# Performance work log

Hardware: AMD Instinct MI355X
Metric: run time of the kernel (lower is better)

## Reference

```python
"""Hybrid bidirectional encoder layer (parallel gated MLA + dilated sliding-window attention, ConvFFN channel mixer,
RMSNorm pre-norm with adaLN conditioning), applied with shared weights to two request groups.

Inputs:  x_prompt (BATCH, SEQ, D_MODEL), x_sample (DEC_BATCH, DEC_SEQ, D_MODEL),
         c_prompt (BATCH, D_MODEL), c_sample (DEC_BATCH, D_MODEL), weights (per-layer ones stacked on a leading DEPTH axis).
Outputs: (y_prompt (BATCH, SEQ, D_MODEL), y_sample (DEC_BATCH, DEC_SEQ, D_MODEL)).
"""
import jax, jax.numpy as jnp
from jax import lax
import numpy as np

D_MODEL = 1024
BATCH = 8
SEQ = 2048
DEPTH = 1
DEC_BATCH = 4
DEC_SEQ = 8192

MLA_HEADS = 16
QK_NOPE = 64
QK_ROPE = 32
V_DIM = 64
Q_LORA = 384
KV_LORA = 256
ROPE_THETA = 10000.0
DIL_CONFIGS = ((128, 1), (512, 4), (2048, 16))
DIL_HEADS_PER_GROUP = 4
DIL_HEADS = DIL_HEADS_PER_GROUP * len(DIL_CONFIGS)
DIL_HEAD_DIM = 64
D_FF = 2816
CONV_WIDTH = 3
Q_BLOCK = 128
EPS = 1e-6
IN_SPLITS = (Q_LORA, KV_LORA, QK_ROPE, 3 * DIL_HEADS * DIL_HEAD_DIM, D_MODEL, D_MODEL)
IN_COLS = Q_LORA + KV_LORA + QK_ROPE + 3 * DIL_HEADS * DIL_HEAD_DIM + 2 * D_MODEL


def rmsnorm(x, g):
    xf = x.astype(jnp.float32)
    y = xf * lax.rsqrt(jnp.mean(xf * xf, axis=-1, keepdims=True) + EPS)
    return (y * g.astype(jnp.float32)).astype(x.dtype)


def rope_cos_sin(seq_len):
    inv = ROPE_THETA ** (-jnp.arange(0, QK_ROPE, 2, dtype=jnp.float32) / QK_ROPE)
    ang = jnp.arange(seq_len, dtype=jnp.float32)[:, None] * inv[None, :]
    return jnp.cos(ang), jnp.sin(ang)


def apply_rope(x, cos, sin):
    cos = cos.astype(x.dtype)
    sin = sin.astype(x.dtype)
    x1, x2 = jnp.split(x, 2, axis=-1)
    return jnp.concatenate([x1 * cos - x2 * sin, x1 * sin + x2 * cos], axis=-1)


def mla_attention(q_nope, q_rope, k_nope, k_rope, v):
    B, S, H, _ = q_nope.shape
    nb = S // Q_BLOCK
    scale = (QK_NOPE + QK_ROPE) ** -0.5
    qn = q_nope.reshape(B, nb, Q_BLOCK, H, QK_NOPE).transpose(1, 0, 2, 3, 4)
    qr = q_rope.reshape(B, nb, Q_BLOCK, H, QK_ROPE).transpose(1, 0, 2, 3, 4)

    def block(args):
        qn_b, qr_b = args
        s = (jnp.einsum('bqhd,bkhd->bhqk', qn_b, k_nope)
             + jnp.einsum('bqhr,bkr->bhqk', qr_b, k_rope)).astype(jnp.float32) * scale
        p = jax.nn.softmax(s, axis=-1)
        return jnp.einsum('bhqk,bkhd->bqhd', p.astype(v.dtype), v)

    o = lax.map(block, (qn, qr))
    return o.transpose(1, 0, 2, 3, 4).reshape(B, S, H * V_DIM)


def dilated_group_attention(q, k, v, slopes, window, dilation):
    B, S, Hg, dh = q.shape
    n_side = (window // 2) // dilation
    pad = n_side * dilation
    offsets = jnp.arange(-n_side, n_side + 1) * dilation
    kp = jnp.pad(k, ((0, 0), (pad, pad), (0, 0), (0, 0)))
    vp = jnp.pad(v, ((0, 0), (pad, pad), (0, 0), (0, 0)))
    alibi = -slopes[:, None] * jnp.abs(offsets).astype(jnp.float32)[None, :]
    scale = dh ** -0.5
    nb = S // Q_BLOCK
    qb = q.reshape(B, nb, Q_BLOCK, Hg, dh).transpose(1, 0, 2, 3, 4)
    starts = jnp.arange(nb) * Q_BLOCK

    def block(args):
        q_b, t0 = args
        pos = t0 + jnp.arange(Q_BLOCK)[:, None] + offsets[None, :]
        valid = (pos >= 0) & (pos < S)
        idx = pos + pad
        k_g = jnp.take(kp, idx, axis=1)
        v_g = jnp.take(vp, idx, axis=1)
        s = jnp.einsum('bqhd,bqjhd->bhqj', q_b, k_g).astype(jnp.float32) * scale + alibi[None, :, None, :]
        s = jnp.where(valid[None, None], s, -jnp.inf)
        lse = jax.nn.logsumexp(s, axis=-1)
        p = jnp.exp(s - lse[..., None])
        o = jnp.einsum('bhqj,bqjhd->bqhd', p.astype(v.dtype), v_g)
        return o, lse.transpose(0, 2, 1)

    o, lse = lax.map(block, (qb, starts))
    o = o.transpose(1, 0, 2, 3, 4).reshape(B, S, Hg, dh)
    lse = lse.transpose(1, 0, 2, 3).reshape(B, S, Hg)
    return o, lse


def dwconv_centered(u, w, b):
    S = u.shape[1]
    half = CONV_WIDTH // 2
    up = jnp.pad(u, ((0, 0), (half, half), (0, 0)))
    out = b
    for j in range(CONV_WIDTH):
        out = out + up[:, j:j + S] * w[j]
    return out


def encoder_layer(x, c, ada_w, ada_b, norm1_g, w_in, q_norm_g, kv_norm_g, w_uq, w_ukv,
                  p_a, p_b, w_out, norm2_g, w_up, conv_w, conv_b, w_down):
    B, S, D = x.shape
    mod = jnp.einsum('bd,de->be', jax.nn.silu(c), ada_w) + ada_b
    sh1, sc1, gt1, sh2, sc2, gt2 = jnp.split(mod, 6, axis=-1)

    h = rmsnorm(x, norm1_g) * (1 + sc1[:, None]) + sh1[:, None]
    z = jnp.einsum('bsd,de->bse', h, w_in)
    cuts = list(np.cumsum(IN_SPLITS)[:-1])
    c_q, c_kv, k_r, qkv_d, gate_a, gate_b = jnp.split(z, cuts, axis=-1)

    q = jnp.einsum('bsr,re->bse', rmsnorm(c_q, q_norm_g), w_uq).reshape(B, S, MLA_HEADS, QK_NOPE + QK_ROPE)
    q_nope, q_rope = q[..., :QK_NOPE], q[..., QK_NOPE:]
    kv = jnp.einsum('bsr,re->bse', rmsnorm(c_kv, kv_norm_g), w_ukv).reshape(B, S, MLA_HEADS, QK_NOPE + V_DIM)
    k_nope, v_a = kv[..., :QK_NOPE], kv[..., QK_NOPE:]
    cos, sin = rope_cos_sin(S)
    q_rope = apply_rope(q_rope, cos[:, None, :], sin[:, None, :])
    k_rope = apply_rope(k_r, cos, sin)
    o_a = mla_attention(q_nope, q_rope, k_nope, k_rope, v_a)

    qkv = qkv_d.reshape(B, S, 3, DIL_HEADS, DIL_HEAD_DIM)
    slopes = 2.0 ** (-8.0 * jnp.arange(1, DIL_HEADS + 1, dtype=jnp.float32) / DIL_HEADS)
    outs, lses = [], []
    for g, (window, dilation) in enumerate(DIL_CONFIGS):
        hs = slice(g * DIL_HEADS_PER_GROUP, (g + 1) * DIL_HEADS_PER_GROUP)
        o_g, lse_g = dilated_group_attention(qkv[:, :, 0, hs], qkv[:, :, 1, hs], qkv[:, :, 2, hs],
                                             slopes[hs], window, dilation)
        outs.append(o_g)
        lses.append(lse_g)
    wts = jax.nn.softmax(jnp.stack(lses, axis=0), axis=0)
    o_b = jnp.sum(wts[..., None].astype(x.dtype) * jnp.stack(outs, axis=0), axis=0)
    o_b = o_b.reshape(B, S, DIL_HEADS_PER_GROUP * DIL_HEAD_DIM)

    g_a = jax.nn.sigmoid(gate_a.astype(jnp.float32)).astype(x.dtype)
    g_b = jax.nn.sigmoid(gate_b.astype(jnp.float32)).astype(x.dtype)
    merged = g_a * jnp.einsum('bse,ed->bsd', o_a, p_a) + g_b * jnp.einsum('bse,ed->bsd', o_b, p_b)
    x = x + gt1[:, None] * jnp.einsum('bsd,de->bse', merged, w_out)

    h2 = rmsnorm(x, norm2_g) * (1 + sc2[:, None]) + sh2[:, None]
    up = jnp.einsum('bsd,df->bsf', h2, w_up)
    u, gv = jnp.split(up, 2, axis=-1)
    u = dwconv_centered(u, conv_w, conv_b)
    ff = jnp.einsum('bsf,fd->bsd', jax.nn.gelu(u) * gv, w_down)
    x = x + gt2[:, None] * ff
    return x


def setup_inputs(seed: int = 0) -> dict:
    key = jax.random.key(seed)
    ks = jax.random.split(key, 24)
    f32 = jnp.float32

    def nrm(k, shape, fan_in):
        return jax.random.normal(k, shape, f32) * (fan_in ** -0.5)

    def gain(k, shape):
        return 1.0 + 0.05 * jax.random.normal(k, shape, f32)

    L = DEPTH
    return {
        'x_prompt': jax.random.normal(ks[0], (BATCH, SEQ, D_MODEL), f32),
        'x_sample': jax.random.normal(ks[1], (DEC_BATCH, DEC_SEQ, D_MODEL), f32),
        'c_prompt': jax.random.normal(ks[2], (BATCH, D_MODEL), f32),
        'c_sample': jax.random.normal(ks[3], (DEC_BATCH, D_MODEL), f32),
        'ada_w': nrm(ks[4], (L, D_MODEL, 6 * D_MODEL), D_MODEL),
        'ada_b': 0.02 * jax.random.normal(ks[5], (L, 6 * D_MODEL), f32),
        'norm1_g': gain(ks[6], (L, D_MODEL)),
        'w_in': nrm(ks[7], (L, D_MODEL, IN_COLS), D_MODEL),
        'q_norm_g': gain(ks[8], (L, Q_LORA)),
        'kv_norm_g': gain(ks[9], (L, KV_LORA)),
        'w_uq': nrm(ks[10], (L, Q_LORA, MLA_HEADS * (QK_NOPE + QK_ROPE)), Q_LORA),
        'w_ukv': nrm(ks[11], (L, KV_LORA, MLA_HEADS * (QK_NOPE + V_DIM)), KV_LORA),
        'p_a': nrm(ks[12], (L, MLA_HEADS * V_DIM, D_MODEL), MLA_HEADS * V_DIM),
        'p_b': nrm(ks[13], (L, DIL_HEADS_PER_GROUP * DIL_HEAD_DIM, D_MODEL), DIL_HEADS_PER_GROUP * DIL_HEAD_DIM),
        'w_out': nrm(ks[14], (L, D_MODEL, D_MODEL), D_MODEL),
        'norm2_g': gain(ks[15], (L, D_MODEL)),
        'w_up': nrm(ks[16], (L, D_MODEL, 2 * D_FF), D_MODEL),
        'conv_w': nrm(ks[17], (L, CONV_WIDTH, D_FF), CONV_WIDTH),
        'conv_b': 0.02 * jax.random.normal(ks[18], (L, D_FF), f32),
        'w_down': nrm(ks[19], (L, D_FF, D_MODEL), D_FF),
        'normf_g': gain(ks[20], (D_MODEL,)),
    }


def reference(x_prompt, x_sample, c_prompt, c_sample, ada_w, ada_b, norm1_g, w_in, q_norm_g, kv_norm_g,
              w_uq, w_ukv, p_a, p_b, w_out, norm2_g, w_up, conv_w, conv_b, w_down, normf_g):
    def trunk(x, c):
        for l in range(DEPTH):
            x = encoder_layer(x, c, ada_w[l], ada_b[l], norm1_g[l], w_in[l], q_norm_g[l], kv_norm_g[l],
                              w_uq[l], w_ukv[l], p_a[l], p_b[l], w_out[l], norm2_g[l], w_up[l],
                              conv_w[l], conv_b[l], w_down[l])
        return rmsnorm(x, normf_g)

    y_prompt = trunk(x_prompt, c_prompt)
    y_sample = trunk(x_sample, c_sample)
    return (y_prompt, y_sample)
```

## Files before the change

kernel.hip:

```cpp
#include <hip/hip_runtime.h>
#include <hip/hip_cooperative_groups.h>
#include <cstdio>
#include <cstdint>
namespace cg = cooperative_groups;

#ifndef MEGA
#define MEGA 1
#endif

#define LAS __attribute__((address_space(3)))
typedef unsigned short bf16_t;
typedef short bf16x8 __attribute__((ext_vector_type(8)));
typedef short s16x4 __attribute__((ext_vector_type(4)));
typedef float f32x2 __attribute__((ext_vector_type(2)));
typedef float f32x4 __attribute__((ext_vector_type(4)));
typedef float f32x16 __attribute__((ext_vector_type(16)));
typedef unsigned u32x2 __attribute__((ext_vector_type(2)));
typedef unsigned u32x4 __attribute__((ext_vector_type(4)));

constexpr int D = 1024, CH = 16384, NCHUNK = 3, ZLD = 5120, NUP = 5632, DFF = 2816;

constexpr float EPS = 1e-6f, LOG2E = 1.4426950408889634f, LN2 = 0.6931471805599453f;
constexpr float QSCALE = 0.10206207261596577f * LOG2E;
constexpr float DSCALE = 0.125f * LOG2E;

constexpr size_t MiB = 1u << 20;
constexpr size_t WS_WIN = 2 * MiB, WS_WUQ = 12 * MiB, WS_WUKV = 14 * MiB, WS_PA = 15 * MiB, WS_PB = 17 * MiB, WS_WOUT = 18 * MiB,
                 WS_WUP = 20 * MiB, WS_WDOWN = 31 * MiB;
constexpr size_t WS_MOD = 37 * MiB, WS_ROPE = 38 * MiB  , WS_RSTD = 39 * MiB + 512 * 1024;
constexpr size_t WS_H = 40 * MiB, WS_Z = 72 * MiB, WS_Q = 232 * MiB, WS_KF = 280 * MiB, WS_V = 328 * MiB, WS_OA = 360 * MiB, WS_OB = 392 * MiB,
                 WS_OG = 400 * MiB, WS_LSE = 448 * MiB, WS_T = 232 * MiB, WS_MERGED = 296 * MiB, WS_UP = 72 * MiB, WS_ACT = 248 * MiB, WS_END = 449 * MiB;

constexpr int LDS_BYTES = 147456;

__device__ __forceinline__ unsigned cvt_pk_bf16(float lo, float hi) { unsigned r; asm volatile("v_cvt_pk_bf16_f32 %0, %1, %2" : "=v"(r) : "v"(lo), "v"(hi)); return r; }
__device__ __forceinline__ float bf2f(unsigned short b) { return __uint_as_float((unsigned)b << 16); }
__device__ __forceinline__ float bflo(unsigned w) { return __uint_as_float(w << 16); }
__device__ __forceinline__ float bfhi(unsigned w) { return __uint_as_float(w & 0xffff0000u); }
__device__ __forceinline__ float wave_sum(float v) {
#pragma unroll
    for (int o = 1; o < 64; o <<= 1) v += __shfl_xor(v, o);
    return v;
}
__device__ __forceinline__ float swap_max(float m) { auto rr = __builtin_amdgcn_permlane32_swap(__float_as_uint(m), __float_as_uint(m), false, false); return fmaxf(__uint_as_float(rr[0]), __uint_as_float(rr[1])); }
__device__ __forceinline__ float swap_add(float m) { auto rr = __builtin_amdgcn_permlane32_swap(__float_as_uint(m), __float_as_uint(m), false, false); return __uint_as_float(rr[0]) + __uint_as_float(rr[1]); }
__device__ __forceinline__ s16x4 vtr(LAS const unsigned char* p) { return __builtin_bit_cast(s16x4, __builtin_amdgcn_ds_read_tr16_b64_v4i16((LAS s16x4*)p)); }
__device__ __forceinline__ float sigmoidf_(float x) { return __builtin_amdgcn_rcpf(1.0f + __builtin_amdgcn_exp2f(-x * LOG2E)); }

struct ChunkP { const float* x; float* out; int S, Sshift, nseq, seqbase; };

namespace pg8 {
constexpr int BM = 256, BK = 64, HALF = 128, HTB = HALF * BK * 2, STAGE_BYTES = 8 * HTB, NXCD = 8, WGM = 8;
__host__ __device__ __forceinline__ int lds_byte(int r, int c) { const int st = (r >> 4) * 2 + (c >> 5), rr = r & 15, cc = c & 31, ob = rr * 64 + cc * 2; return st * 1024 + (ob ^ (((ob >> 9) & 1) << 5)); }
__host__ __device__ __forceinline__ void stage_rc(int b, int& R, int& C) { const int st = b / 1024, sb = b % 1024, swz = sb ^ (((sb >> 9) & 1) << 5); R = (st >> 1) * 16 + swz / 64; C = (st & 1) * 32 + (swz % 64) / 2; }
__host__ __device__ __forceinline__ int perm32(int rho) { const int n = rho >> 4, i = rho & 15; return 8 * (i >> 2) + 4 * n + (i & 3); }
struct Unit { int pm, pn; };
struct Gemm { const bf16_t* A; const bf16_t* Bt; int M, N, K, lda; };
struct StaticOrder {
    int nM, nN, nwg, G, c;
    __device__ void init(int M, int N, int G_, int c_) { nM = M / BM; nN = N / BM; nwg = nM * nN; G = G_; c = c_; }
    __device__ bool next(int i, Unit& u) const {
        const long L = (long)i * G + c; if (L >= nwg) return false;
        int wgid = (int)L; { const int q = nwg / NXCD, r = nwg % NXCD, xcd = wgid % NXCD, off = wgid / NXCD; wgid = (xcd < r ? xcd * (q + 1) : r * (q + 1) + (xcd - r) * q) + off; }
        const int nig = WGM * nN, gid = wgid / nig, fm = gid * WGM, gsz = (nM - fm) < WGM ? (nM - fm) : WGM;
        u.pm = fm + ((wgid % nig) % gsz); u.pn = (wgid % nig) / gsz; return true;
    }
};

template <class Epi, class Sched>
__device__ __forceinline__ void gemm_phase(LAS unsigned char* lds, const Gemm g, const Sched& S, const Epi& E, int tid_in) {
    int tid_ = tid_in; asm volatile("" : "+v"(tid_));
    const int tid = tid_, wid = __builtin_amdgcn_readfirstlane(tid >> 6), lane = tid & 63, wr = wid >> 2, wc = wid & 3, fr = lane & 15, fq = lane >> 4;
    const int K = g.K, nt = K / BK, lda = g.lda;
    unsigned voffA[2], voffB[2];
#pragma unroll
    for (int i = 0; i < 2; ++i) { int R, C; stage_rc(tid * 16 + i * 8192, R, C); const int Rb = (R & ~31) + perm32(R & 31);
        voffA[i] = (unsigned)(R * lda + C) * 2u; voffB[i] = (unsigned)(Rb * K + C) * 2u; }
    const size_t kstep = (size_t)(BK * 2);
    const size_t hstepA = (size_t)HALF * lda * 2, hstepB = (size_t)HALF * K * 2;
    const size_t tstepA = 2 * hstepA, tstepB = 2 * hstepB;
    const unsigned ldsw = (unsigned)wid * 1024u;
    const int aoff = lds_byte(wr * 64 + fr, fq * 8), boff = lds_byte(wc * 32 + fr, fq * 8);
#define PG8_SA(b, h) (((b) * 2 + (h)) * HTB)
#define PG8_SB(b, h) ((4 + (b) * 2 + (h)) * HTB)
#define PG8_STAGE(bufoff, gbase, voff) do { _Pragma("unroll") for (int _i = 0; _i < 2; ++_i) \
        __builtin_amdgcn_global_load_lds((const unsigned*)((const char*)(gbase) + (voff)[_i]), (LAS unsigned*)(lds + (bufoff) + ldsw + _i * 8192), 16, 0, 0); } while (0)
#define PG8_LDA(dst, b, h) do { _Pragma("unroll") for (int m = 0; m < 4; ++m) _Pragma("unroll") for (int k = 0; k < 2; ++k) dst[m][k] = *(const LAS bf16x8*)(lds + PG8_SA(b, h) + aoff + m * 2048 + k * 1024); } while (0)
#define PG8_LDB(dst, b, h) do { _Pragma("unroll") for (int n = 0; n < 2; ++n) _Pragma("unroll") for (int k = 0; k < 2; ++k) dst[n][k] = *(const LAS bf16x8*)(lds + PG8_SB(b, h) + boff + n * 2048 + k * 1024); } while (0)
#define PG8_MMA(ai, bj, At, Bt) do { __builtin_amdgcn_s_setprio(1); _Pragma("unroll") for (int m = 0; m < 4; ++m) _Pragma("unroll") for (int n = 0; n < 2; ++n) _Pragma("unroll") for (int k = 0; k < 2; ++k) \
        acc[ai][bj][m][n] = __builtin_amdgcn_mfma_f32_16x16x32_bf16(Bt[n][k], At[m][k], acc[ai][bj][m][n], 0, 0, 0); __builtin_amdgcn_s_setprio(0); } while (0)
#define PG8_WAIT_V(n) asm volatile("s_waitcnt vmcnt(" #n ")" ::: "memory")
#define PG8_WAIT_L(n) asm volatile("s_waitcnt lgkmcnt(" #n ")" ::: "memory")
#define PG8_BAR __builtin_amdgcn_s_barrier()
#define PG8_SCHED __builtin_amdgcn_sched_barrier(0)
    Unit cur, nxt; int ui = 0;
    if (!S.next(0, cur)) return;
    f32x4 acc[2][2][4][2];
#pragma unroll
    for (int a = 0; a < 2; ++a)
#pragma unroll
        for (int b = 0; b < 2; ++b)
#pragma unroll
            for (int m = 0; m < 4; ++m)
#pragma unroll
                for (int n = 0; n < 2; ++n) acc[a][b][m][n] = (f32x4){0.f, 0.f, 0.f, 0.f};
    bf16x8 At[4][2], B0[2][2], B1[2][2];
    const char* cA = (const char*)g.A + (size_t)cur.pm * tstepA; const char* cB = (const char*)g.Bt + (size_t)cur.pn * tstepB;
    PG8_STAGE(PG8_SB(0, 0), cB, voffB); PG8_STAGE(PG8_SB(0, 1), cB + hstepB, voffB); PG8_STAGE(PG8_SA(0, 0), cA, voffA); PG8_STAGE(PG8_SA(0, 1), cA + hstepA, voffA);
    if (wr == 1) PG8_BAR;
    PG8_WAIT_V(2); PG8_BAR;
    PG8_STAGE(PG8_SB(1, 0), cB + kstep, voffB); PG8_STAGE(PG8_SA(1, 0), cA + kstep, voffA); PG8_STAGE(PG8_SB(1, 1), cB + hstepB + kstep, voffB);
    PG8_WAIT_V(6); PG8_BAR;
    for (;;) {
        const bool has_next = S.next(ui + 1, nxt);
        const char* nA = has_next ? (const char*)g.A + (size_t)nxt.pm * tstepA : cA; const char* nB = has_next ? (const char*)g.Bt + (size_t)nxt.pn * tstepB : cB;
        for (int t = 0; t < nt; t += 2) {
            const bool last = (t == nt - 2);
            const char* a1 = cA + (size_t)(t + 1) * kstep;
            const char* a2 = last ? nA : cA + (size_t)(t + 2) * kstep; const char* b2 = last ? nB : cB + (size_t)(t + 2) * kstep;
            const char* a3 = a2 + kstep; const char* b3 = b2 + kstep;
            PG8_LDB(B0, 0, 0); PG8_LDB(B1, 0, 1); PG8_SCHED; PG8_LDA(At, 0, 0); PG8_STAGE(PG8_SA(1, 1), a1 + hstepA, voffA);
            PG8_WAIT_V(8); PG8_WAIT_L(0); PG8_BAR; PG8_MMA(0, 0, At, B0); PG8_MMA(0, 1, At, B1); PG8_BAR; PG8_SCHED;
            PG8_LDA(At, 0, 1); PG8_STAGE(PG8_SB(0, 0), b2, voffB); PG8_STAGE(PG8_SB(0, 1), b2 + hstepB, voffB); PG8_STAGE(PG8_SA(0, 0), a2, voffA);
            PG8_WAIT_V(8); PG8_WAIT_L(0); PG8_BAR; PG8_MMA(1, 0, At, B0); PG8_MMA(1, 1, At, B1); PG8_BAR; PG8_SCHED;
            PG8_LDB(B0, 1, 0); PG8_LDB(B1, 1, 1); PG8_SCHED; PG8_LDA(At, 1, 0); PG8_STAGE(PG8_SA(0, 1), a2 + hstepA, voffA);
            PG8_WAIT_V(8); PG8_WAIT_L(0); PG8_BAR; PG8_MMA(0, 0, At, B0); PG8_MMA(0, 1, At, B1); PG8_BAR; PG8_SCHED;
            PG8_LDA(At, 1, 1); PG8_STAGE(PG8_SB(1, 0), b3, voffB); PG8_STAGE(PG8_SB(1, 1), b3 + hstepB, voffB); PG8_STAGE(PG8_SA(1, 0), a3, voffA);
            PG8_WAIT_V(8); PG8_WAIT_L(0); PG8_BAR; PG8_MMA(1, 0, At, B0); PG8_MMA(1, 1, At, B1); PG8_BAR; PG8_SCHED;
        }
        if (wr == 0) PG8_BAR;
        E(acc, cur, wr, wc, fr, fq);
        if (!has_next) break;
#pragma unroll
        for (int a = 0; a < 2; ++a)
#pragma unroll
            for (int b = 0; b < 2; ++b)
#pragma unroll
                for (int m = 0; m < 4; ++m)
#pragma unroll
                    for (int n = 0; n < 2; ++n) acc[a][b][m][n] = (f32x4){0.f, 0.f, 0.f, 0.f};
        cur = nxt; cA = nA; cB = nB; ++ui;
        if (wr == 1) PG8_BAR;
    }
    PG8_WAIT_V(0);
    PG8_BAR;
#undef PG8_SA
#undef PG8_SB
#undef PG8_STAGE
#undef PG8_LDA
#undef PG8_LDB
#undef PG8_MMA
#undef PG8_WAIT_V
#undef PG8_WAIT_L
#undef PG8_BAR
#undef PG8_SCHED
}

#define EPI_ARGS const f32x4 (&acc)[2][2][4][2], const Unit& u, int wr, int wc, int fr, int fq
__device__ __forceinline__ u32x4 pack8(f32x4 v0, f32x4 v1) { u32x4 w; w.x = cvt_pk_bf16(v0[0], v0[1]); w.y = cvt_pk_bf16(v0[2], v0[3]); w.z = cvt_pk_bf16(v1[0], v1[1]); w.w = cvt_pk_bf16(v1[2], v1[3]); return w; }

struct EpiStore {
    bf16_t* O; int ldc; int sig_pn;
    __device__ __forceinline__ void operator()(EPI_ARGS) const {
        const int row0 = u.pm * BM + wr * 64 + fr, col0 = u.pn * BM + wc * 32 + 8 * fq; const bool sig = u.pn >= sig_pn;
#pragma unroll
        for (int ai = 0; ai < 2; ++ai)
#pragma unroll
            for (int m = 0; m < 4; ++m) { bf16_t* rowp = O + (size_t)(row0 + ai * HALF + m * 16) * ldc + col0;
#pragma unroll
                for (int bj = 0; bj < 2; ++bj) { f32x4 v0 = acc[ai][bj][m][0], v1 = acc[ai][bj][m][1];
                    if (sig) {
#pragma unroll
                        for (int e = 0; e < 4; ++e) { v0[e] = sigmoidf_(v0[e]); v1[e] = sigmoidf_(v1[e]); } }
                    *(u32x4*)(rowp + bj * HALF) = pack8(v0, v1); } }
    }
};
struct EpiQ {
    bf16_t* Q; const float* rstd; const float* rope; int S, Sshift;
    __device__ __forceinline__ void operator()(EPI_ARGS) const {
        const int row0 = u.pm * BM + wr * 64 + fr;
#pragma unroll
        for (int ai = 0; ai < 2; ++ai)
#pragma unroll
            for (int m = 0; m < 4; ++m) { const int row = row0 + ai * HALF + m * 16; const int seq = row >> Sshift, pos = row & (S - 1);
                const float sc = rstd[2 * row] * QSCALE;
#pragma unroll
                for (int bj = 0; bj < 2; ++bj) { const int g32 = 8 * u.pn + 4 * bj + wc; const int head = g32 / 3, gl = g32 - 3 * head;
                    f32x4 v0 = acc[ai][bj][m][0] * sc, v1 = acc[ai][bj][m][1] * sc;
                    if (gl == 2) { const f32x4 cs = *(const f32x4*)(rope + (size_t)pos * 16 + 4 * fq), sn = *(const f32x4*)(rope + 131072 + (size_t)pos * 16 + 4 * fq);
                        f32x4 w0, w1;
                        w0[0] = v0[0] * cs[0] - v0[1] * sn[0]; w0[1] = v0[0] * sn[0] + v0[1] * cs[0];
                        w0[2] = v0[2] * cs[1] - v0[3] * sn[1]; w0[3] = v0[2] * sn[1] + v0[3] * cs[1];
                        w1[0] = v1[0] * cs[2] - v1[1] * sn[2]; w1[1] = v1[0] * sn[2] + v1[1] * cs[2];
                        w1[2] = v1[2] * cs[3] - v1[3] * sn[3]; w1[3] = v1[2] * sn[3] + v1[3] * cs[3];
                        v0 = w0; v1 = w1; }
                    *(u32x4*)(Q + ((size_t)((seq * 16 + head) << Sshift) + pos) * 96 + gl * 32 + 8 * fq) = pack8(v0, v1); }
                asm volatile("" ::: "memory"); }
    }
};
struct EpiKV {
    bf16_t* KF; bf16_t* V; const float* rstd; int S, Sshift;
    __device__ __forceinline__ void operator()(EPI_ARGS) const {
        const int row0 = u.pm * BM + wr * 64 + fr; const bool isv = u.pn >= 4;
#pragma unroll
        for (int ai = 0; ai < 2; ++ai)
#pragma unroll
            for (int m = 0; m < 4; ++m) { const int row = row0 + ai * HALF + m * 16; const int seq = row >> Sshift, pos = row & (S - 1);
                const float sc = rstd[2 * row + 1];
#pragma unroll
                for (int bj = 0; bj < 2; ++bj) { const int col = (u.pn & 3) * BM + bj * HALF + wc * 32 + 8 * fq; const int head = col >> 6, d = col & 63;
                    const f32x4 v0 = acc[ai][bj][m][0] * sc, v1 = acc[ai][bj][m][1] * sc; const size_t tok = (size_t)((seq * 16 + head) << Sshift) + pos;
                    bf16_t* p = isv ? V + tok * 64 + d : KF + tok * 96 + d;
                    *(u32x4*)p = pack8(v0, v1); }
                asm volatile("" ::: "memory"); }
    }
};
struct EpiGateA {
    float* T; const bf16_t* Z;
    __device__ __forceinline__ void operator()(EPI_ARGS) const {
        const int row0 = u.pm * BM + wr * 64 + fr, col0 = u.pn * BM + wc * 32 + 8 * fq;
#pragma unroll
        for (int ai = 0; ai < 2; ++ai)
#pragma unroll
            for (int m = 0; m < 4; ++m) { const int row = row0 + ai * HALF + m * 16;
#pragma unroll
                for (int bj = 0; bj < 2; ++bj) { const int col = col0 + bj * HALF; const u32x4 gw = *(const u32x4*)(Z + (size_t)row * ZLD + 3072 + col);
                    f32x4 v0 = acc[ai][bj][m][0], v1 = acc[ai][bj][m][1];
                    v0[0] *= bflo(gw.x); v0[1] *= bfhi(gw.x); v0[2] *= bflo(gw.y); v0[3] *= bfhi(gw.y); v1[0] *= bflo(gw.z); v1[1] *= bfhi(gw.z); v1[2] *= bflo(gw.w); v1[3] *= bfhi(gw.w);
                    float* tp = T + (size_t)row * D + col; *(f32x4*)tp = v0; *(f32x4*)(tp + 4) = v1; }
                asm volatile("" ::: "memory"); }
    }
};
struct EpiGateB {
    const float* T; const bf16_t* Z; bf16_t* O;
    __device__ __forceinline__ void operator()(EPI_ARGS) const {
        const int row0 = u.pm * BM + wr * 64 + fr, col0 = u.pn * BM + wc * 32 + 8 * fq;
#pragma unroll
        for (int ai = 0; ai < 2; ++ai)
#pragma unroll
            for (int m = 0; m < 4; ++m) { const int row = row0 + ai * HALF + m * 16;
#pragma unroll
                for (int bj = 0; bj < 2; ++bj) { const int col = col0 + bj * HALF; const u32x4 gw = *(const u32x4*)(Z + (size_t)row * ZLD + 4096 + col);
                    const float* tp = T + (size_t)row * D + col; f32x4 v0 = *(const f32x4*)tp, v1 = *(const f32x4*)(tp + 4);
                    const f32x4 a0 = acc[ai][bj][m][0], a1 = acc[ai][bj][m][1];
                    v0[0] += a0[0] * bflo(gw.x); v0[1] += a0[1] * bfhi(gw.x); v0[2] += a0[2] * bflo(gw.y); v0[3] += a0[3] * bfhi(gw.y);
                    v1[0] += a1[0] * bflo(gw.z); v1[1] += a1[1] * bfhi(gw.z); v1[2] += a1[2] * bflo(gw.w); v1[3] += a1[3] * bfhi(gw.w);
                    *(u32x4*)(O + (size_t)row * D + col) = pack8(v0, v1); }
                asm volatile("" ::: "memory"); }
    }
};
struct EpiResid {
    const float* base; float* out; const float* mod; int goff, Sshift, seqbase;
    __device__ __forceinline__ void operator()(EPI_ARGS) const {
        const int row0 = u.pm * BM + wr * 64 + fr, col0 = u.pn * BM + wc * 32 + 8 * fq;
        const float* gt = mod + (size_t)(seqbase + ((u.pm * BM) >> Sshift)) * 6144 + goff + col0;
        f32x4 g[2][2];
#pragma unroll
        for (int bj = 0; bj < 2; ++bj) { g[bj][0] = *(const f32x4*)(gt + bj * HALF); g[bj][1] = *(const f32x4*)(gt + bj * HALF + 4); }
#pragma unroll
        for (int ai = 0; ai < 2; ++ai)
#pragma unroll
            for (int m = 0; m < 4; ++m) { const size_t off = (size_t)(row0 + ai * HALF + m * 16) * D + col0;
#pragma unroll
                for (int bj = 0; bj < 2; ++bj) { const f32x4 b0 = *(const f32x4*)(base + off + bj * HALF), b1 = *(const f32x4*)(base + off + bj * HALF + 4);
                    *(f32x4*)(out + off + bj * HALF) = b0 + g[bj][0] * acc[ai][bj][m][0]; *(f32x4*)(out + off + bj * HALF + 4) = b1 + g[bj][1] * acc[ai][bj][m][1]; }
                if (m & 1) asm volatile("" ::: "memory"); }
    }
};

struct EpiAny {
    int kind;
    bf16_t* O; int ldc; int sig_pn;
    bf16_t* Q; bf16_t* KF; bf16_t* V; const float* rstd; const float* rope; int S, Sshift;
    float* T; const bf16_t* Z;
    const float* base; float* out; const float* mod; int goff, seqbase;
    __device__ __forceinline__ void operator()(EPI_ARGS) const {
        if (kind == 0) { EpiStore e{O, ldc, sig_pn}; e(acc, u, wr, wc, fr, fq); }
        else if (kind == 1) { EpiQ e{Q, rstd, rope, S, Sshift}; e(acc, u, wr, wc, fr, fq); }
        else if (kind == 2) { EpiKV e{KF, V, rstd, S, Sshift}; e(acc, u, wr, wc, fr, fq); }
        else if (kind == 3) { EpiGateA e{T, Z}; e(acc, u, wr, wc, fr, fq); }
        else if (kind == 4) { EpiGateB e{T, Z, O}; e(acc, u, wr, wc, fr, fq); }
        else { EpiResid e{base, out, mod, goff, Sshift, seqbase}; e(acc, u, wr, wc, fr, fq); }
    }
};
}

__device__ const float ROPE_INV[16] = {1.000000000e+00f, 5.623413324e-01f, 3.162277639e-01f, 1.778279394e-01f, 1.000000015e-01f, 5.623413250e-02f, 3.162277490e-02f, 1.778279431e-02f,
                                       9.999999776e-03f, 5.623413250e-03f, 3.162277630e-03f, 1.778279431e-03f, 1.000000047e-03f, 5.623413017e-04f, 3.162277571e-04f, 1.778279402e-04f};
__device__ __forceinline__ int perm_rope(int i) { return i < 16 ? 2 * i : 2 * (i - 16) + 1; }
__device__ __forceinline__ int rowmap(int kind, int n) {
    if (kind == 1) return n < 640 ? n : (n < 672 ? 640 + perm_rope(n - 640) : n + 96);
    if (kind == 2) { const int h = n / 96, c = n - h * 96; return c < 64 ? n : h * 96 + 64 + perm_rope(c - 64); }
    if (kind == 3) { const int h = n >> 7, c = n & 127; return c < 64 ? h * 64 + c : 1024 + h * 64 + (c - 64); }
    return n;
}
__device__ __forceinline__ void transpose_item(const float* W, int K, int N, bf16_t* WT, int kind, const float* ks, LAS float* scr, int item, int lane) {
    const int nblk = N / 32, kb = item / nblk, nb = item - kb * nblk, k0 = 64 * kb, n0 = 32 * nb;
#pragma unroll 8
    for (int i = 0; i < 32; ++i) { const int kk = 2 * i + (lane >> 5); float w = W[(size_t)(k0 + kk) * N + n0 + (lane & 31)]; if (ks) w *= ks[k0 + kk]; scr[kk * 33 + (lane & 31)] = w; }
    asm volatile("s_waitcnt lgkmcnt(0)" ::: "memory");
    const int c = lane & 7;
#pragma unroll
    for (int j = 0; j < 4; ++j) { const int n = (lane >> 3) + 8 * j; const LAS float* s = scr + (8 * c) * 33 + n;
        u32x4 o; o.x = cvt_pk_bf16(s[0 * 33], s[1 * 33]); o.y = cvt_pk_bf16(s[2 * 33], s[3 * 33]); o.z = cvt_pk_bf16(s[4 * 33], s[5 * 33]); o.w = cvt_pk_bf16(s[6 * 33], s[7 * 33]);
        *(u32x4*)(WT + (size_t)rowmap(kind, n0 + n) * K + k0 + 8 * c) = o; }
    asm volatile("s_waitcnt lgkmcnt(0)" ::: "memory");
}

__device__ __forceinline__ void norm_mod_row(const float* xrow, bf16_t* orow, const float* g, const float* sc, const float* sh, int lane) {
    const f32x4* xr = (const f32x4*)xrow + lane; f32x4 v[4]; float s = 0.f;
#pragma unroll
    for (int j = 0; j < 4; ++j) { v[j] = xr[64 * j]; s += (v[j].x * v[j].x + v[j].y * v[j].y) + (v[j].z * v[j].z + v[j].w * v[j].w); }
    const float rstd = 1.0f / sqrtf(wave_sum(s) * (1.f / D) + EPS);
    u32x2* o8 = (u32x2*)orow + lane;
#pragma unroll
    for (int j = 0; j < 4; ++j) { const f32x4 gg = ((const f32x4*)g)[lane + 64 * j], ss = ((const f32x4*)sc)[lane + 64 * j], hh = ((const f32x4*)sh)[lane + 64 * j];
        const f32x4 o = v[j] * rstd * gg * (ss + 1.0f) + hh; u32x2 w; w.x = cvt_pk_bf16(o.x, o.y); w.y = cvt_pk_bf16(o.z, o.w); o8[64 * j] = w; }
}
__device__ __forceinline__ void final_norm_row(float* xrow, const float* g, int lane) {
    f32x4* xr = (f32x4*)xrow + lane; f32x4 v[4]; float s = 0.f;
#pragma unroll
    for (int j = 0; j < 4; ++j) { v[j] = xr[64 * j]; s += (v[j].x * v[j].x + v[j].y * v[j].y) + (v[j].z * v[j].z + v[j].w * v[j].w); }
    const float rstd = 1.0f / sqrtf(wave_sum(s) * (1.f / D) + EPS);
#pragma unroll
    for (int j = 0; j < 4; ++j) xr[64 * j] = v[j] * rstd * ((const f32x4*)g)[lane + 64 * j];
}

__device__ __forceinline__ void dil_task(const bf16_t* Z, float* OG, float* LSE, int S, int task, LAS unsigned char* wl, int lane_in) {
    int lane = lane_in; asm volatile("" : "+v"(lane));
    const int r32 = lane & 31, hi = lane >> 5;
    const int bps = S >> 5, tps = 12 * bps;
    const int seq = task / tps; const int rem = task - seq * tps; const int hd = rem / bps; const int blk = rem - hd * bps;
    const int g = hd >> 2, sh = 2 * g, dl = 1 << sh; const int r = blk & (dl - 1), bi = blk >> sh;
    const int i0 = bi * 32, nsub = S >> sh;
    const size_t rowbase = (size_t)seq * S;
    const int tq = r + ((i0 + r32) << sh);
    const bf16_t* qp = Z + (rowbase + tq) * ZLD + 768 + hd * 64 + 8 * hi;
    bf16x8 qf[4];
#pragma unroll
    for (int s = 0; s < 4; ++s) qf[s] = *(const bf16x8*)(qp + 16 * s);
    f32x16 sc[5];
#pragma unroll
    for (int c = 0; c < 5; ++c) {
        int ik = i0 - 64 + 32 * c + r32; ik = ik < 0 ? 0 : (ik > nsub - 1 ? nsub - 1 : ik);
        const bf16_t* kp = Z + (rowbase + r + ((size_t)ik << sh)) * ZLD + 1536 + hd * 64 + 8 * hi;
        bf16x8 kf[4];
#pragma unroll
        for (int s = 0; s < 4; ++s) kf[s] = *(const bf16x8*)(kp + 16 * s);
        f32x16 a = {};
#pragma unroll
        for (int s = 0; s < 4; ++s) a = __builtin_amdgcn_mfma_f32_32x32x16_bf16(kf[s], qf[s], a, 0, 0, 0);
        sc[c] = a;
        asm volatile("" ::: "memory");
    }
    const float cb = __builtin_amdgcn_exp2f(-0.6666666667f * (float)(hd + 1)) * LOG2E * (float)dl;
    float mx = -INFINITY;
#pragma unroll
    for (int c = 0; c < 5; ++c)
#pragma unroll
        for (int e = 0; e < 16; ++e) {
            const int kvl = 32 * c + (e & 3) + 8 * (e >> 2) + 4 * hi; const int delta = kvl - 64 - r32; const int ik = i0 + r32 + delta;
            const int ad = delta < 0 ? -delta : delta; const bool valid = (ad <= 64) && (ik >= 0) && (ik < nsub);
            float v = sc[c][e] * DSCALE - cb * (float)ad; v = valid ? v : -INFINITY; sc[c][e] = v; mx = fmaxf(mx, v);
        }
    mx = swap_max(mx);
    float ls = 0.f;
#pragma unroll
    for (int c = 0; c < 5; ++c)
#pragma unroll
        for (int e = 0; e < 16; ++e) { const float p = __builtin_amdgcn_exp2f(sc[c][e] - mx); sc[c][e] = p; ls += p; }
    ls = swap_add(ls);
    f32x16 o0 = {}, o1 = {};
    const int vb = ((lane >> 4) & 1) * 32 + (lane & 3) * 8 + (4 * hi + ((lane & 15) >> 2)) * 64;
#pragma unroll
    for (int c = 0; c < 5; ++c) {
        u32x4 vv[4];
#pragma unroll
        for (int i = 0; i < 4; ++i) { const int row = (lane >> 3) + 8 * i; int ik = i0 - 64 + 32 * c + row; ik = ik < 0 ? 0 : (ik > nsub - 1 ? nsub - 1 : ik);
            vv[i] = *(const u32x4*)(Z + (rowbase + r + ((size_t)ik << sh)) * ZLD + 2304 + hd * 64 + (lane & 7) * 8); }
        asm volatile("s_waitcnt lgkmcnt(0)" ::: "memory");
#pragma unroll
        for (int i = 0; i < 4; ++i) { const int row = (lane >> 3) + 8 * i; *(LAS u32x4*)(wl + ((lane & 7) >> 2) * 2048 + row * 64 + (lane & 3) * 16) = vv[i]; }
        asm volatile("s_waitcnt lgkmcnt(0)" ::: "memory");
#pragma unroll
        for (int s = 0; s < 2; ++s) {
            u32x4 pw; pw.x = cvt_pk_bf16(sc[c][8 * s + 0], sc[c][8 * s + 1]); pw.y = cvt_pk_bf16(sc[c][8 * s + 2], sc[c][8 * s + 3]); pw.z = cvt_pk_bf16(sc[c][8 * s + 4], sc[c][8 * s + 5]); pw.w = cvt_pk_bf16(sc[c][8 * s + 6], sc[c][8 * s + 7]);
            const bf16x8 pf = __builtin_bit_cast(bf16x8, pw);
            { const s16x4 lo = vtr(wl + vb + s * 1024), hh = vtr(wl + vb + s * 1024 + 512); const bf16x8 vf = {lo[0], lo[1], lo[2], lo[3], hh[0], hh[1], hh[2], hh[3]};
              o0 = __builtin_amdgcn_mfma_f32_32x32x16_bf16(vf, pf, o0, 0, 0, 0); }
            { const s16x4 lo = vtr(wl + vb + 2048 + s * 1024), hh = vtr(wl + vb + 2048 + s * 1024 + 512); const bf16x8 vf = {lo[0], lo[1], lo[2], lo[3], hh[0], hh[1], hh[2], hh[3]};
              o1 = __builtin_amdgcn_mfma_f32_32x32x16_bf16(vf, pf, o1, 0, 0, 0); }
        }
    }
    const float inv = 1.0f / ls; const size_t rq = rowbase + tq;
    float* op = OG + (rq * 12 + hd) * 64 + 4 * hi;
#pragma unroll
    for (int i = 0; i < 4; ++i) {
        *(f32x4*)(op + 8 * i) = (f32x4){o0[4 * i] * inv, o0[4 * i + 1] * inv, o0[4 * i + 2] * inv, o0[4 * i + 3] * inv};
        *(f32x4*)(op + 32 + 8 * i) = (f32x4){o1[4 * i] * inv, o1[4 * i + 1] * inv, o1[4 * i + 2] * inv, o1[4 * i + 3] * inv};
    }
    if (hi == 0) LSE[rq * 12 + hd] = (mx + __builtin_amdgcn_logf(ls)) * LN2;
}

namespace mla {
constexpr int KPITCH = 208, KBYTES = 64 * KPITCH, VBYTES = 8192, BUF = KBYTES + VBYTES;
__device__ __forceinline__ void attn_unit(const bf16_t* Qh, const bf16_t* Kh, const bf16_t* Vh, bf16_t* Oh  , int S, int qb, LAS unsigned char* lds, int tid) {
    const int lane = tid & 63, r32 = lane & 31, hi = lane >> 5; const int wid = __builtin_amdgcn_readfirstlane(tid >> 6);
    const int qrow = qb * 256 + wid * 32 + r32;
    const bf16_t* Qw = Qh + (size_t)qrow * 96 + 8 * hi;
    bf16x8 qf[6];
#pragma unroll
    for (int s = 0; s < 6; ++s) qf[s] = *(const bf16x8*)(Qw + 16 * s);
    const int kc0 = tid, kc1 = tid + 512; const bool has1 = tid < 256;
    const unsigned kd0 = (unsigned)((kc0 / 12) * KPITCH + (kc0 % 12) * 16), kd1 = (unsigned)((kc1 / 12) * KPITCH + (kc1 % 12) * 16);
    const unsigned vd = (unsigned)(KBYTES + ((tid & 7) >> 2) * 4096 + (tid >> 3) * 64 + (tid & 3) * 16);
    const u32x4* Kg = (const u32x4*)Kh; const u32x4* Vg = (const u32x4*)Vh;
    const int NT = S >> 6;
    u32x4 ka = Kg[kc0], kb = has1 ? Kg[kc1] : (u32x4){0u, 0u, 0u, 0u}, va = Vg[tid];
    *(LAS u32x4*)(lds + kd0) = ka; if (has1) *(LAS u32x4*)(lds + kd1) = kb; *(LAS u32x4*)(lds + vd) = va;
    __syncthreads();
    f32x16 o0 = {}, o1 = {}; float mrun = -INFINITY, lrun = 0.f;
    const unsigned kfo = (unsigned)(r32 * KPITCH + hi * 16);
    const unsigned vb = (unsigned)(KBYTES + ((lane >> 4) & 1) * 32 + (lane & 3) * 8 + (4 * hi + ((lane & 15) >> 2)) * 64);
    for (int t = 0; t < NT; ++t) {
        const unsigned cur = (unsigned)(t & 1) * BUF, nxt = BUF - cur; const bool more = t + 1 < NT;
        if (more) { ka = Kg[(size_t)(t + 1) * 768 + kc0]; if (has1) kb = Kg[(size_t)(t + 1) * 768 + kc1]; va = Vg[(size_t)(t + 1) * 512 + tid]; }
        f32x16 p0 = {}, p1 = {};
#pragma unroll
        for (int s = 0; s < 6; ++s) {
            const bf16x8 a0 = *(const LAS bf16x8*)(lds + cur + kfo + s * 32), a1 = *(const LAS bf16x8*)(lds + cur + kfo + 32 * KPITCH + s * 32);
            p0 = __builtin_amdgcn_mfma_f32_32x32x16_bf16(a0, qf[s], p0, 0, 0, 0); p1 = __builtin_amdgcn_mfma_f32_32x32x16_bf16(a1, qf[s], p1, 0, 0, 0);
        }
        float rm = fmaxf(p0[0], p1[0]);
#pragma unroll
        for (int e = 1; e < 16; ++e) rm = fmaxf(rm, fmaxf(p0[e], p1[e]));
        rm = swap_max(rm);
        if (__any(rm > mrun)) { const float mn = fmaxf(mrun, rm); const float al = __builtin_amdgcn_exp2f(mrun - mn); mrun = mn; lrun *= al;
#pragma unroll
            for (int e = 0; e < 16; ++e) { o0[e] *= al; o1[e] *= al; } }
        float rs = 0.f;
#pragma unroll
        for (int e = 0; e < 16; ++e) { p0[e] = __builtin_amdgcn_exp2f(p0[e] - mrun); p1[e] = __builtin_amdgcn_exp2f(p1[e] - mrun); rs += p0[e] + p1[e]; }
        lrun += rs;
#pragma unroll
        for (int ks = 0; ks < 4; ++ks) {
            u32x4 pw;
            if (ks < 2) { const int b = 8 * ks; pw.x = cvt_pk_bf16(p0[b], p0[b + 1]); pw.y = cvt_pk_bf16(p0[b + 2], p0[b + 3]); pw.z = cvt_pk_bf16(p0[b + 4], p0[b + 5]); pw.w = cvt_pk_bf16(p0[b + 6], p0[b + 7]); }
            else { const int b = 8 * (ks - 2); pw.x = cvt_pk_bf16(p1[b], p1[b + 1]); pw.y = cvt_pk_bf16(p1[b + 2], p1[b + 3]); pw.z = cvt_pk_bf16(p1[b + 4], p1[b + 5]); pw.w = cvt_pk_bf16(p1[b + 6], p1[b + 7]); }
            const bf16x8 pf = __builtin_bit_cast(bf16x8, pw);
            { const s16x4 lo = vtr(lds + cur + vb + ks * 1024), hh = vtr(lds + cur + vb + ks * 1024 + 512); const bf16x8 vf = {lo[0], lo[1], lo[2], lo[3], hh[0], hh[1], hh[2], hh[3]};
              o0 = __builtin_amdgcn_mfma_f32_32x32x16_bf16(vf, pf, o0, 0, 0, 0); }
            { const s16x4 lo = vtr(lds + cur + vb + 4096 + ks * 1024), hh = vtr(lds + cur + vb + 4096 + ks * 1024 + 512); const bf16x8 vf = {lo[0], lo[1], lo[2], lo[3], hh[0], hh[1], hh[2], hh[3]};
              o1 = __builtin_amdgcn_mfma_f32_32x32x16_bf16(vf, pf, o1, 0, 0, 0); }
        }
        if (more) { *(LAS u32x4*)(lds + nxt + kd0) = ka; if (has1) *(LAS u32x4*)(lds + nxt + kd1) = kb; *(LAS u32x4*)(lds + nxt + vd) = va; }
        __syncthreads();
    }
    const float inv = 1.0f / swap_add(lrun);
    bf16_t* op = Oh + (size_t)qrow * D + 4 * hi;
#pragma unroll
    for (int i = 0; i < 4; ++i) {
        u32x2 w0; w0.x = cvt_pk_bf16(o0[4 * i] * inv, o0[4 * i + 1] * inv); w0.y = cvt_pk_bf16(o0[4 * i + 2] * inv, o0[4 * i + 3] * inv); *(u32x2*)(op + 8 * i) = w0;
        u32x2 w1; w1.x = cvt_pk_bf16(o1[4 * i] * inv, o1[4 * i + 1] * inv); w1.y = cvt_pk_bf16(o1[4 * i + 2] * inv, o1[4 * i + 3] * inv); *(u32x2*)(op + 32 + 8 * i) = w1;
    }
}
}

#define XB_TMO      128
#define XB_XCNT(j)  (256  + 64 * (j))
#define XB_XSUB(j)  (1280 + 64 * (j))
#define XB_XGEN(j)  (2304 + 64 * (j))
#define XB_TOP      3328
#define XB_TOPGEN   3392
#define XCD_BAR_WORDS 3456
#define XB_SPIN_CAP (1u << 20)
__device__ __forceinline__ unsigned xb_ld(unsigned* p)              { return __hip_atomic_load(p, __ATOMIC_RELAXED, __HIP_MEMORY_SCOPE_AGENT); }
__device__ __forceinline__ unsigned xb_add(unsigned* p, unsigned v) { return __hip_atomic_fetch_add(p, v, __ATOMIC_RELAXED, __HIP_MEMORY_SCOPE_AGENT); }
__device__ __forceinline__ unsigned xb_xcc_id() { return (unsigned)__builtin_amdgcn_s_getreg((3 << 11) | 20) & 0xFu; }
#define XB_SPIN(cond, bar) do { unsigned _sp = 0; while (cond) { __builtin_amdgcn_s_sleep(1); \
    if ((++_sp & 255u) == 0u) { if (xb_ld(&(bar)[XB_TMO])) break; if (_sp > XB_SPIN_CAP) { atomicAdd(&(bar)[XB_TMO], 1u); break; } } } } while (0)
struct XcdBarrier { unsigned* bar; unsigned x; volatile LAS unsigned* st; };
__device__ __forceinline__ XcdBarrier xcd_barrier_post(unsigned* bar, volatile LAS unsigned* st, int tid) {
    XcdBarrier b; b.bar = bar; b.x = xb_xcc_id(); b.st = st;
    if (tid == 0) (void)xb_add(&bar[XB_XCNT(b.x)], 1u);
    return b;
}
__device__ __forceinline__ void xcd_barrier_complete(unsigned* bar, unsigned x, unsigned& nloc, unsigned& nx) {
    const unsigned G = gridDim.x * gridDim.y * gridDim.z;
    unsigned sum, cnt, mine, sp = 0u;
    for (;;) {
        sum = 0u; cnt = 0u; mine = 0u;
#pragma unroll
        for (unsigned j = 0; j < 16; ++j) { const unsigned c = xb_ld(&bar[XB_XCNT(j)]); sum += c; cnt += (c > 0u) ? 1u : 0u; mine = (j == x) ? c : mine; }
        if (sum == G) break;
        __builtin_amdgcn_s_sleep(1);
        if ((++sp & 255u) == 0u) { if (xb_ld(&bar[XB_TMO])) break; if (sp > XB_SPIN_CAP) { atomicAdd(&bar[XB_TMO], 1u); break; } }
    }
    nloc = mine > 0u ? mine : 1u; nx = cnt > 0u ? cnt : 1u;
}
__device__ __forceinline__ void xcd_barrier(const XcdBarrier& b, int tid) {
    asm volatile("s_waitcnt vmcnt(0)" ::: "memory");
    __syncthreads();
    if (tid == 0) {
        unsigned* bar = b.bar;
        __builtin_amdgcn_s_waitcnt(0);
        unsigned nloc = b.st[0], nx = b.st[1];
        if (nloc == 0u) { xcd_barrier_complete(bar, b.x, nloc, nx); b.st[0] = nloc; b.st[1] = nx; }
        const unsigned old = xb_add(&bar[XB_XSUB(b.x)], 1u);
        const unsigned gen = old / nloc;
        if (old + 1u == (gen + 1u) * nloc) {
            __builtin_amdgcn_fence(__ATOMIC_RELEASE, "agent");
            asm volatile("s_waitcnt vmcnt(0)" ::: "memory");
            const unsigned og = xb_add(&bar[XB_TOP], 1u);
            const unsigned tg = og / nx;
            if (og + 1u == (tg + 1u) * nx) xb_add(&bar[XB_TOPGEN], 1u);
            else XB_SPIN(xb_ld(&bar[XB_TOPGEN]) == tg, bar);
            __builtin_amdgcn_fence(__ATOMIC_ACQUIRE, "agent");
            xb_add(&bar[XB_XGEN(b.x)], 1u);
            asm volatile("s_waitcnt vmcnt(0)" ::: "memory");
        } else {
            XB_SPIN(xb_ld(&bar[XB_XGEN(b.x)]) == gen, bar);
            __builtin_amdgcn_fence(__ATOMIC_ACQUIRE, "agent");
            asm volatile("s_waitcnt vmcnt(0)" ::: "memory");
        }
    }
    __syncthreads();
}

constexpr int SPC = 13, NSTEP = 1 + SPC * NCHUNK + 1;
struct Args { const float* in[21]; float* out; unsigned char* ws; int ph_lo, ph_hi; };

__global__ void __launch_bounds__(512, 2) fwd_kernel(Args args) {
    extern __shared__ __attribute__((aligned(16))) unsigned char lds_raw[];
    LAS unsigned char* lds = (LAS unsigned char*)lds_raw;
    const int wave0 = __builtin_amdgcn_readfirstlane(threadIdx.x >> 6);
#if MEGA
    volatile LAS unsigned* bst = (volatile LAS unsigned*)(lds + 131072 + 352);
    if (threadIdx.x < 2) bst[threadIdx.x] = 0u;
    __syncthreads();
    XcdBarrier xbar = xcd_barrier_post((unsigned*)args.ws + 4096, bst, (int)threadIdx.x);
#endif
    for (int ph = args.ph_lo; ph < args.ph_hi; ++ph) {
    int tid_l = wave0 * 64 + (int)__builtin_amdgcn_mbcnt_hi(~0u, __builtin_amdgcn_mbcnt_lo(~0u, 0u)); asm volatile("" : "+v"(tid_l));
    unsigned char* ws = args.ws; asm volatile("" : "+s"(ws));
    const int tid = tid_l, lane = tid & 63; const int wave = wave0;
    const int G = gridDim.x, bx = blockIdx.x; const int vcu = (G % 8 == 0) ? (bx % 8) * (G / 8) + bx / 8 : bx;
    const int gw = vcu * 8 + wave, NGW = G * 8;
    bf16_t* Win_t = (bf16_t*)(ws + WS_WIN); bf16_t* Wuq_t = (bf16_t*)(ws + WS_WUQ); bf16_t* Wukv_t = (bf16_t*)(ws + WS_WUKV); bf16_t* Pa_t = (bf16_t*)(ws + WS_PA);
    bf16_t* Pb_t = (bf16_t*)(ws + WS_PB); bf16_t* Wout_t = (bf16_t*)(ws + WS_WOUT); bf16_t* Wup_t = (bf16_t*)(ws + WS_WUP); bf16_t* Wdown_t = (bf16_t*)(ws + WS_WDOWN);
    float* MOD = (float*)(ws + WS_MOD); float* ROPE = (float*)(ws + WS_ROPE); float* RSTD = (float*)(ws + WS_RSTD);
    bf16_t* Hb = (bf16_t*)(ws + WS_H); bf16_t* Zb = (bf16_t*)(ws + WS_Z); bf16_t* Qb = (bf16_t*)(ws + WS_Q); bf16_t* KFb = (bf16_t*)(ws + WS_KF); bf16_t* Vb = (bf16_t*)(ws + WS_V);
    bf16_t* OAb = (bf16_t*)(ws + WS_OA); bf16_t* OBb = (bf16_t*)(ws + WS_OB); float* OGb = (float*)(ws + WS_OG); float* LSEb = (float*)(ws + WS_LSE);
    float* Tb = (float*)(ws + WS_T); bf16_t* MGb = (bf16_t*)(ws + WS_MERGED); bf16_t* UPb = (bf16_t*)(ws + WS_UP); bf16_t* ACTb = (bf16_t*)(ws + WS_ACT);
    bool sync_after = true;
        if (ph == 0) {
            if (bx < 96) {
                LAS float* sl = (LAS float*)lds;
                LAS float* part = (LAS float*)(lds + 49152);
                for (int idx = tid; idx < 12 * 1024; idx += 512) { const int b = idx >> 10, d = idx & 1023; const float c = b < 8 ? args.in[2][b * 1024 + d] : args.in[3][(b - 8) * 1024 + d];
                    sl[d * 12 + b] = c / (1.0f + __expf(-c)); }
                __syncthreads();
                const int e = bx * 64 + lane; float acc[12];
#pragma unroll
                for (int b = 0; b < 12; ++b) acc[b] = 0.f;
                const float* wp = args.in[4] + (size_t)(wave * 128) * 6144 + e;
#pragma unroll 8
                for (int d = 0; d < 128; ++d) { const float w = wp[(size_t)d * 6144]; const LAS f32x4* s4 = (const LAS f32x4*)(sl + (wave * 128 + d) * 12);
                    const f32x4 a = s4[0], b4 = s4[1], c4 = s4[2];
                    acc[0] += a.x * w; acc[1] += a.y * w; acc[2] += a.z * w; acc[3] += a.w * w; acc[4] += b4.x * w; acc[5] += b4.y * w; acc[6] += b4.z * w; acc[7] += b4.w * w;
                    acc[8] += c4.x * w; acc[9] += c4.y * w; acc[10] += c4.z * w; acc[11] += c4.w * w; }
#pragma unroll
                for (int b = 0; b < 12; ++b) part[(wave * 12 + b) * 64 + lane] = acc[b];
                __syncthreads();
                if (wave == 0) {
#pragma unroll
                    for (int b = 0; b < 12; ++b) { float s = args.in[5][e];
#pragma unroll
                        for (int w = 0; w < 8; ++w) s += part[(w * 12 + b) * 64 + lane];
                        MOD[b * 6144 + e] = s; } }
                __syncthreads();
            }
            for (int idx = bx * 512 + tid; idx < 8192 * 16; idx += G * 512) { const int pos = idx >> 4, i = idx & 15; const float ang = (float)pos * ROPE_INV[i];
                const double tt = (double)ang * 0.15915494309189535; const float fr_ = (float)(tt - floor(tt));
                ROPE[idx] = __builtin_amdgcn_cosf(fr_); ROPE[131072 + idx] = __builtin_amdgcn_sinf(fr_); }
            {
                LAS float* scr = (LAS float*)(lds + wave * 16384);
                constexpr int I_IN = 16 * 157, I_UQ = 6 * 48, I_UKV = 4 * 64, I_PA = 16 * 32, I_PB = 4 * 32, I_OUT = 16 * 32, I_UP = 16 * 176, I_DOWN = 44 * 32;
                constexpr int NITEMS = I_IN + I_UQ + I_UKV + I_PA + I_PB + I_OUT + I_UP + I_DOWN;
                for (int it = gw; it < NITEMS; it += NGW) {
                    int r = it; const float* W; int K, N, kind = 0; bf16_t* WT; const float* ks = nullptr;
                    if (r < I_IN) { W = args.in[7]; K = 1024; N = 5024; WT = Win_t; kind = 1; }
                    else if ((r -= I_IN) < I_UQ) { W = args.in[10]; K = 384; N = 1536; WT = Wuq_t; kind = 2; ks = args.in[8]; }
                    else if ((r -= I_UQ) < I_UKV) { W = args.in[11]; K = 256; N = 2048; WT = Wukv_t; kind = 3; ks = args.in[9]; }
                    else if ((r -= I_UKV) < I_PA) { W = args.in[12]; K = 1024; N = 1024; WT = Pa_t; }
                    else if ((r -= I_PA) < I_PB) { W = args.in[13]; K = 256; N = 1024; WT = Pb_t; }
                    else if ((r -= I_PB) < I_OUT) { W = args.in[14]; K = 1024; N = 1024; WT = Wout_t; }
                    else if ((r -= I_OUT) < I_UP) { W = args.in[16]; K = 1024; N = 5632; WT = Wup_t; }
                    else { r -= I_UP; W = args.in[19]; K = 2816; N = 1024; WT = Wdown_t; }
                    transpose_item(W, K, N, WT, kind, ks, scr, r, lane);
                }
                for (int idx = bx * 512 + tid; idx < 96 * 128; idx += G * 512) *(u32x4*)(Win_t + (size_t)672 * 1024 + (size_t)idx * 8) = (u32x4){0u, 0u, 0u, 0u};
            }
            __syncthreads();
        } else if (ph == NSTEP - 1) {
            float* o = args.out + (size_t)(NCHUNK - 1) * CH * D;
            for (int m = gw; m < CH; m += NGW) final_norm_row(o + (size_t)m * D, args.in[20], lane);
        } else {
            const int c = (ph - 1) / SPC, k = (ph - 1) - SPC * c;
            ChunkP P;
            if (c == 0) { P.x = args.in[0]; P.S = 2048; P.Sshift = 11; P.nseq = 8; P.seqbase = 0; }
            else { P.x = args.in[1] + (size_t)(c - 1) * CH * D; P.S = 8192; P.Sshift = 13; P.nseq = 2; P.seqbase = 8 + 2 * (c - 1); }
            P.out = args.out + (size_t)c * CH * D;
            sync_after = !(k == 3 || k == 6);
            pg8::Gemm g{}; pg8::EpiAny E{}; bool is_gemm = true;
            E.S = P.S; E.Sshift = P.Sshift; E.seqbase = P.seqbase; E.rstd = RSTD; E.rope = ROPE; E.Z = Zb; E.T = Tb; E.mod = MOD;
            if (k == 1) { g = pg8::Gemm{Hb, Win_t, CH, ZLD, 1024, 1024}; E.kind = 0; E.O = Zb; E.ldc = ZLD; E.sig_pn = 12; }
            else if (k == 3) { g = pg8::Gemm{Zb, Wuq_t, CH, 1536, 384, ZLD}; E.kind = 1; E.Q = Qb; }
            else if (k == 4) { g = pg8::Gemm{Zb + 384, Wukv_t, CH, 2048, 256, ZLD}; E.kind = 2; E.KF = KFb; E.V = Vb; }
            else if (k == 6) { g = pg8::Gemm{OAb, Pa_t, CH, 1024, 1024, 1024}; E.kind = 3; }
            else if (k == 7) { g = pg8::Gemm{OBb, Pb_t, CH, 1024, 256, 256}; E.kind = 4; E.O = MGb; }
            else if (k == 8) { g = pg8::Gemm{MGb, Wout_t, CH, 1024, 1024, 1024}; E.kind = 5; E.base = P.x; E.out = P.out; E.goff = 2048; }
            else if (k == 10) { g = pg8::Gemm{Hb, Wup_t, CH, NUP, 1024, 1024}; E.kind = 0; E.O = UPb; E.ldc = NUP; E.sig_pn = 1 << 30; }
            else if (k == 12) { g = pg8::Gemm{ACTb, Wdown_t, CH, 1024, DFF, DFF}; E.kind = 5; E.base = P.out; E.out = P.out; E.goff = 5120; }
            else is_gemm = false;
            if (is_gemm) { pg8::StaticOrder S; S.init(g.M, g.N, G, bx); pg8::gemm_phase(lds, g, S, E, tid); }
            else if (k == 0) {
                if (c > 0) { float* o = args.out + (size_t)(c - 1) * CH * D; for (int m = gw; m < CH; m += NGW) final_norm_row(o + (size_t)m * D, args.in[20], lane); }
                for (int m = gw; m < CH; m += NGW) { const float* md = MOD + (size_t)(P.seqbase + (m >> P.Sshift)) * 6144;
                    norm_mod_row(P.x + (size_t)m * D, Hb + (size_t)m * D, args.in[6], md + 1024, md, lane); }
            } else if (k == 2) {
                for (int m = gw; m < CH; m += NGW) {
                    const unsigned* zr = (const unsigned*)(Zb + (size_t)m * ZLD);
                    float sq = 0.f, skv = 0.f;
#pragma unroll
                    for (int j = 0; j < 3; ++j) { const unsigned w = zr[lane + 64 * j]; const float a = bflo(w), b = bfhi(w); sq += a * a + b * b; }
#pragma unroll
                    for (int j = 0; j < 2; ++j) { const unsigned w = zr[192 + lane + 64 * j]; const float a = bflo(w), b = bfhi(w); skv += a * a + b * b; }
                    sq = wave_sum(sq); skv = wave_sum(skv);
                    if (lane == 0) { RSTD[2 * m] = 1.0f / sqrtf(sq * (1.f / 384.f) + EPS); RSTD[2 * m + 1] = 1.0f / sqrtf(skv * (1.f / 256.f) + EPS); }
                    const int seq = m >> P.Sshift, pos = m & (P.S - 1);
                    unsigned pr = 0u;
                    { const int i = lane & 15; const unsigned w = zr[320 + i]; const float a = bflo(w), b = bfhi(w); const float cs = ROPE[pos * 16 + i], sn = ROPE[131072 + pos * 16 + i];
                      pr = cvt_pk_bf16(a * cs - b * sn, a * sn + b * cs); }
                    u32x4 o; const int b4 = 4 * (lane & 3);
                    o.x = __shfl(pr, b4); o.y = __shfl(pr, b4 + 1); o.z = __shfl(pr, b4 + 2); o.w = __shfl(pr, b4 + 3);
                    const int head = lane >> 2;
                    *(u32x4*)(KFb + ((size_t)((seq * 16 + head) << P.Sshift) + pos) * 96 + 64 + 8 * (lane & 3)) = o;
                }
                LAS unsigned char* wl = lds + wave * 4096;
                for (int task = gw; task < CH * 12 / 32; task += NGW) dil_task(Zb, OGb, LSEb, P.S, task, wl, lane);
            } else if (k == 5) {
                for (int it = bx * 512 + tid; it < CH * 32; it += G * 512) { const int row = it >> 5, j = (it >> 3) & 3, d8 = (it & 7) * 8;
                    const float l0 = LSEb[row * 12 + j], l1 = LSEb[row * 12 + 4 + j], l2 = LSEb[row * 12 + 8 + j]; const float mx = fmaxf(l0, fmaxf(l1, l2));
                    float w0 = __expf(l0 - mx), w1 = __expf(l1 - mx), w2 = __expf(l2 - mx); const float inv = 1.0f / (w0 + w1 + w2); w0 *= inv; w1 *= inv; w2 *= inv;
                    const float* p0 = OGb + ((size_t)row * 12 + j) * 64 + d8; const float* p1 = p0 + 4 * 64; const float* p2 = p0 + 8 * 64;
                    const f32x4 a0 = *(const f32x4*)p0 * w0 + *(const f32x4*)p1 * w1 + *(const f32x4*)p2 * w2;
                    const f32x4 a1 = *(const f32x4*)(p0 + 4) * w0 + *(const f32x4*)(p1 + 4) * w1 + *(const f32x4*)(p2 + 4) * w2;
                    *(u32x4*)(OBb + (size_t)row * 256 + j * 64 + d8) = pg8::pack8(a0, a1); }
                const int nqb = P.S >> 8, nunits = P.nseq * 16 * nqb;
                for (int uidx = vcu; uidx < nunits; uidx += G) { const int pair = uidx / nqb, qb = uidx - pair * nqb; const int seq = pair >> 4, head = pair & 15;
                    const size_t hb = (size_t)pair << P.Sshift;
                    mla::attn_unit(Qb + hb * 96, KFb + hb * 96, Vb + hb * 64, OAb + ((size_t)seq << P.Sshift) * D + head * 64, P.S, qb, lds, tid); }
            } else if (k == 9) {
                for (int m = gw; m < CH; m += NGW) { const float* md = MOD + (size_t)(P.seqbase + (m >> P.Sshift)) * 6144;
                    norm_mod_row(P.out + (size_t)m * D, Hb + (size_t)m * D, args.in[15], md + 4096, md + 3072, lane); }
            } else if (k == 11) {
                if (tid < 352) {
                    const int f0 = tid * 8; float w0[8], w1[8], w2[8], cb[8];
#pragma unroll
                    for (int e = 0; e < 8; ++e) { w0[e] = args.in[17][f0 + e]; w1[e] = args.in[17][DFF + f0 + e]; w2[e] = args.in[17][2 * DFF + f0 + e]; cb[e] = args.in[18][f0 + e]; }
                    for (int blk = vcu; blk < CH / 64; blk += G) {
                        const int r0 = blk * 64; const int pos0 = r0 & (P.S - 1);
                        const bf16_t* up = UPb + (size_t)r0 * NUP + f0;
                        u32x4 prev = (u32x4){0u, 0u, 0u, 0u}; if (pos0 > 0) prev = *(const u32x4*)(up - NUP);
                        u32x4 curv = *(const u32x4*)up;
#pragma unroll 4
                        for (int i = 0; i < 64; ++i) {
                            u32x4 nxt = (u32x4){0u, 0u, 0u, 0u}; if (pos0 + i + 1 < P.S) nxt = *(const u32x4*)(up + (size_t)(i + 1) * NUP);
                            const u32x4 gv = *(const u32x4*)(up + (size_t)i * NUP + DFF);
                            float r[8];
#pragma unroll
                            for (int q = 0; q < 4; ++q) {
                                const float pl = bflo(prev[q]), ph_ = bfhi(prev[q]), cl = bflo(curv[q]), chh = bfhi(curv[q]), nl = bflo(nxt[q]), nh = bfhi(nxt[q]);
                                const float xl = cb[2 * q] + w0[2 * q] * pl + w1[2 * q] * cl + w2[2 * q] * nl, xh = cb[2 * q + 1] + w0[2 * q + 1] * ph_ + w1[2 * q + 1] * chh + w2[2 * q + 1] * nh;
                                const float yl = 0.7978845608028654f * (xl + 0.044715f * xl * xl * xl), yh = 0.7978845608028654f * (xh + 0.044715f * xh * xh * xh);
                                r[2 * q] = xl * sigmoidf_(2.0f * yl) * bflo(gv[q]); r[2 * q + 1] = xh * sigmoidf_(2.0f * yh) * bfhi(gv[q]);
                            }
                            u32x4 o; o.x = cvt_pk_bf16(r[0], r[1]); o.y = cvt_pk_bf16(r[2], r[3]); o.z = cvt_pk_bf16(r[4], r[5]); o.w = cvt_pk_bf16(r[6], r[7]);
                            *(u32x4*)(ACTb + (size_t)(r0 + i) * DFF + f0) = o;
                            prev = curv; curv = nxt;
                        }
                    }
                }
            }
        }
#if MEGA
        if (sync_after && ph + 1 < args.ph_hi) { if (ph == 0) cg::this_grid().sync(); else xcd_barrier(xbar, tid); }
#else
        (void)sync_after;
#endif
    }
}

extern "C" void kernel_launch(void* const* d_in, const int* in_sizes, int n_in, void* d_out, int out_size, void* d_ws, size_t ws_size, hipStream_t stream) {
    static int grid = 0;
    if (grid == 0) {
        if (n_in != 21 || ws_size < WS_END) { fprintf(stderr, "kernel_launch: unexpected n_in %d / ws_size %zu\n", n_in, ws_size); grid = -1; return; }
        int dev = 0, cus = 0, per_cu = 0;
        (void)hipGetDevice(&dev); (void)hipDeviceGetAttribute(&cus, hipDeviceAttributeMultiprocessorCount, dev);
        (void)hipFuncSetAttribute((const void*)fwd_kernel, hipFuncAttributeMaxDynamicSharedMemorySize, LDS_BYTES);
        (void)hipOccupancyMaxActiveBlocksPerMultiprocessor(&per_cu, (const void*)fwd_kernel, 512, LDS_BYTES);
        (void)hipGetLastError();
        if (per_cu < 1) fprintf(stderr, "kernel_launch: occupancy query says %d blocks/CU\n", per_cu);
        grid = cus;
    }
    if (grid < 0) return;
    Args a{};
    for (int i = 0; i < 21; ++i) a.in[i] = (const float*)d_in[i];
    a.out = (float*)d_out; a.ws = (unsigned char*)d_ws;
#if MEGA
    (void)hipMemsetAsync(d_ws, 0, 65536, stream);
    a.ph_lo = 0; a.ph_hi = NSTEP;
    void* kargs[] = {&a};
    hipError_t e = hipLaunchCooperativeKernel((const void*)fwd_kernel, dim3(grid), dim3(512), kargs, LDS_BYTES, stream);
    if (e != hipSuccess) fprintf(stderr, "cooperative launch failed: %s (grid %d)\n", hipGetErrorString(e), grid);
#else
    for (int ph = 0; ph < NSTEP; ++ph) { a.ph_lo = ph; a.ph_hi = ph + 1; hipLaunchKernelGGL(fwd_kernel, dim3(grid), dim3(512), LDS_BYTES, stream, a);
#ifdef PROBE_DUP
        if (ph > 0 && ph < NSTEP - 1 && ((PROBE_DUP >> ((ph - 1) % SPC)) & 1)) hipLaunchKernelGGL(fwd_kernel, dim3(grid), dim3(512), LDS_BYTES, stream, a);
#endif
    }
#endif
}
```

Measured before the change: 5.208 ms.

## Store gate and residual intermediates in bf16, double MLA query rows, retile ConvFFN

The gate temporary T and the post-attention residual x1 are now kept in bf16 instead of fp32. This roughly halves their write and read traffic, and the norm before the MLP reads the bf16 copy. Each MLA attention unit now processes 64 query rows per wave (512 per unit) as two independent online-softmax streams that share every K/V tile. It also adds a threshold-based lazy rescale of the running max. The ConvFFN depthwise stage is retiled into 16-row by 8-channel items spread across all threads, with registers preloaded. The risks are reduced precision in the residual path and higher register pressure in attention and conv.

After: 4.756 ms. -8.7%, faster.

```diff
diff --git a/kernel.hip b/kernel.hip
--- a/kernel.hip
+++ b/kernel.hip
@@ -216,7 +216,7 @@
     }
 };
 struct EpiGateA {
-    float* T; const bf16_t* Z;
+    bf16_t* T; const bf16_t* Z;
     __device__ __forceinline__ void operator()(EPI_ARGS) const {
         const int row0 = u.pm * BM + wr * 64 + fr, col0 = u.pn * BM + wc * 32 + 8 * fq;
 #pragma unroll
@@ -227,12 +227,12 @@
                 for (int bj = 0; bj < 2; ++bj) { const int col = col0 + bj * HALF; const u32x4 gw = *(const u32x4*)(Z + (size_t)row * ZLD + 3072 + col);
                     f32x4 v0 = acc[ai][bj][m][0], v1 = acc[ai][bj][m][1];
                     v0[0] *= bflo(gw.x); v0[1] *= bfhi(gw.x); v0[2] *= bflo(gw.y); v0[3] *= bfhi(gw.y); v1[0] *= bflo(gw.z); v1[1] *= bfhi(gw.z); v1[2] *= bflo(gw.w); v1[3] *= bfhi(gw.w);
-                    float* tp = T + (size_t)row * D + col; *(f32x4*)tp = v0; *(f32x4*)(tp + 4) = v1; }
+                    *(u32x4*)(T + (size_t)row * D + col) = pack8(v0, v1); }
                 asm volatile("" ::: "memory"); }
     }
 };
 struct EpiGateB {
-    const float* T; const bf16_t* Z; bf16_t* O;
+    const bf16_t* T; const bf16_t* Z; bf16_t* O;
     __device__ __forceinline__ void operator()(EPI_ARGS) const {
         const int row0 = u.pm * BM + wr * 64 + fr, col0 = u.pn * BM + wc * 32 + 8 * fq;
 #pragma unroll
@@ -241,7 +241,7 @@
             for (int m = 0; m < 4; ++m) { const int row = row0 + ai * HALF + m * 16;
 #pragma unroll
                 for (int bj = 0; bj < 2; ++bj) { const int col = col0 + bj * HALF; const u32x4 gw = *(const u32x4*)(Z + (size_t)row * ZLD + 4096 + col);
-                    const float* tp = T + (size_t)row * D + col; f32x4 v0 = *(const f32x4*)tp, v1 = *(const f32x4*)(tp + 4);
+                    const u32x4 tw = *(const u32x4*)(T + (size_t)row * D + col); f32x4 v0 = {bflo(tw.x), bfhi(tw.x), bflo(tw.y), bfhi(tw.y)}, v1 = {bflo(tw.z), bfhi(tw.z), bflo(tw.w), bfhi(tw.w)};
                     const f32x4 a0 = acc[ai][bj][m][0], a1 = acc[ai][bj][m][1];
                     v0[0] += a0[0] * bflo(gw.x); v0[1] += a0[1] * bfhi(gw.x); v0[2] += a0[2] * bflo(gw.y); v0[3] += a0[3] * bfhi(gw.y);
                     v1[0] += a1[0] * bflo(gw.z); v1[1] += a1[1] * bfhi(gw.z); v1[2] += a1[2] * bflo(gw.w); v1[3] += a1[3] * bfhi(gw.w);
@@ -250,7 +250,7 @@
     }
 };
 struct EpiResid {
-    const float* base; float* out; const float* mod; int goff, Sshift, seqbase;
+    const float* base; float* out; const float* mod; int goff, Sshift, seqbase; int mode; bf16_t* x1;
     __device__ __forceinline__ void operator()(EPI_ARGS) const {
         const int row0 = u.pm * BM + wr * 64 + fr, col0 = u.pn * BM + wc * 32 + 8 * fq;
         const float* gt = mod + (size_t)(seqbase + ((u.pm * BM) >> Sshift)) * 6144 + goff + col0;
@@ -262,8 +262,11 @@
 #pragma unroll
             for (int m = 0; m < 4; ++m) { const size_t off = (size_t)(row0 + ai * HALF + m * 16) * D + col0;
 #pragma unroll
-                for (int bj = 0; bj < 2; ++bj) { const f32x4 b0 = *(const f32x4*)(base + off + bj * HALF), b1 = *(const f32x4*)(base + off + bj * HALF + 4);
-                    *(f32x4*)(out + off + bj * HALF) = b0 + g[bj][0] * acc[ai][bj][m][0]; *(f32x4*)(out + off + bj * HALF + 4) = b1 + g[bj][1] * acc[ai][bj][m][1]; }
+                for (int bj = 0; bj < 2; ++bj) {
+                    if (mode == 0) { const f32x4 b0 = *(const f32x4*)(base + off + bj * HALF), b1 = *(const f32x4*)(base + off + bj * HALF + 4);
+                        *(u32x4*)(x1 + off + bj * HALF) = pack8(b0 + g[bj][0] * acc[ai][bj][m][0], b1 + g[bj][1] * acc[ai][bj][m][1]); }
+                    else { const u32x4 w = *(const u32x4*)(x1 + off + bj * HALF); const f32x4 b0 = {bflo(w.x), bfhi(w.x), bflo(w.y), bfhi(w.y)}, b1 = {bflo(w.z), bfhi(w.z), bflo(w.w), bfhi(w.w)};
+                        *(f32x4*)(out + off + bj * HALF) = b0 + g[bj][0] * acc[ai][bj][m][0]; *(f32x4*)(out + off + bj * HALF + 4) = b1 + g[bj][1] * acc[ai][bj][m][1]; } }
                 if (m & 1) asm volatile("" ::: "memory"); }
     }
 };
@@ -272,15 +275,15 @@
     int kind;
     bf16_t* O; int ldc; int sig_pn;
     bf16_t* Q; bf16_t* KF; bf16_t* V; const float* rstd; const float* rope; int S, Sshift;
-    float* T; const bf16_t* Z;
-    const float* base; float* out; const float* mod; int goff, seqbase;
+    bf16_t* T; const bf16_t* Z;
+    const float* base; float* out; const float* mod; int goff, seqbase; int rmode; bf16_t* x1;
     __device__ __forceinline__ void operator()(EPI_ARGS) const {
         if (kind == 0) { EpiStore e{O, ldc, sig_pn}; e(acc, u, wr, wc, fr, fq); }
         else if (kind == 1) { EpiQ e{Q, rstd, rope, S, Sshift}; e(acc, u, wr, wc, fr, fq); }
         else if (kind == 2) { EpiKV e{KF, V, rstd, S, Sshift}; e(acc, u, wr, wc, fr, fq); }
         else if (kind == 3) { EpiGateA e{T, Z}; e(acc, u, wr, wc, fr, fq); }
         else if (kind == 4) { EpiGateB e{T, Z, O}; e(acc, u, wr, wc, fr, fq); }
-        else { EpiResid e{base, out, mod, goff, Sshift, seqbase}; e(acc, u, wr, wc, fr, fq); }
+        else { EpiResid e{base, out, mod, goff, Sshift, seqbase, rmode, x1}; e(acc, u, wr, wc, fr, fq); }
     }
 };
 }
@@ -311,6 +314,16 @@
     const f32x4* xr = (const f32x4*)xrow + lane; f32x4 v[4]; float s = 0.f;
 #pragma unroll
     for (int j = 0; j < 4; ++j) { v[j] = xr[64 * j]; s += (v[j].x * v[j].x + v[j].y * v[j].y) + (v[j].z * v[j].z + v[j].w * v[j].w); }
+    const float rstd = 1.0f / sqrtf(wave_sum(s) * (1.f / D) + EPS);
+    u32x2* o8 = (u32x2*)orow + lane;
+#pragma unroll
+    for (int j = 0; j < 4; ++j) { const f32x4 gg = ((const f32x4*)g)[lane + 64 * j], ss = ((const f32x4*)sc)[lane + 64 * j], hh = ((const f32x4*)sh)[lane + 64 * j];
+        const f32x4 o = v[j] * rstd * gg * (ss + 1.0f) + hh; u32x2 w; w.x = cvt_pk_bf16(o.x, o.y); w.y = cvt_pk_bf16(o.z, o.w); o8[64 * j] = w; }
+}
+__device__ __forceinline__ void norm_mod_row16(const bf16_t* xrow, bf16_t* orow, const float* g, const float* sc, const float* sh, int lane) {
+    const u32x2* xr = (const u32x2*)xrow + lane; f32x4 v[4]; float s = 0.f;
+#pragma unroll
+    for (int j = 0; j < 4; ++j) { const u32x2 w = xr[64 * j]; v[j] = (f32x4){bflo(w.x), bfhi(w.x), bflo(w.y), bfhi(w.y)}; s += (v[j].x * v[j].x + v[j].y * v[j].y) + (v[j].z * v[j].z + v[j].w * v[j].w); }
     const float rstd = 1.0f / sqrtf(wave_sum(s) * (1.f / D) + EPS);
     u32x2* o8 = (u32x2*)orow + lane;
 #pragma unroll
@@ -403,67 +416,100 @@
 }
 
 namespace mla {
-constexpr int KPITCH = 208, KBYTES = 64 * KPITCH, VBYTES = 8192, BUF = KBYTES + VBYTES;
+constexpr int KPITCH = 208, KBYTES = 64 * KPITCH, VBYTES = 8192, BUF = KBYTES + VBYTES, QOFF = 2 * BUF, DUMMY = QOFF + 8 * 12288;
+#define MLA_PACK(P, b) (u32x4){cvt_pk_bf16(P[b], P[b + 1]), cvt_pk_bf16(P[b + 2], P[b + 3]), cvt_pk_bf16(P[b + 4], P[b + 5]), cvt_pk_bf16(P[b + 6], P[b + 7])}
+#define SGB(mask, n) __builtin_amdgcn_sched_group_barrier(mask, n, 0)
+__device__ __forceinline__ float max2_(float a, float b) { return __builtin_amdgcn_fmed3f(a, b, INFINITY); }
+constexpr float THR = 8.0f;
+__device__ __forceinline__ void softmax_blk(f32x16& p0, f32x16& p1, f32x16& o0, f32x16& o1, float& mhat, float& lrun, u32x4 (&pf)[4], bool first) {
+    float r0 = max2_(p0[0], p0[1]), r1 = max2_(p1[0], p1[1]);
+#pragma unroll
+    for (int e = 2; e < 16; ++e) { r0 = max2_(r0, p0[e]); r1 = max2_(r1, p1[e]); }
+    const float rm = swap_max(max2_(r0, r1));
+    if (first || __any(rm - mhat > THR)) {
+        const float mn = first ? rm : fmaxf(rm, mhat); const float f = first ? 0.f : __builtin_amdgcn_exp2f(mhat - mn); mhat = mn; lrun *= f;
+#pragma unroll
+        for (int e = 0; e < 16; ++e) { o0[e] *= f; o1[e] *= f; }
+    }
+    float s0 = 0.f, s1 = 0.f;
+#pragma unroll
+    for (int e = 0; e < 16; ++e) { p0[e] = __builtin_amdgcn_exp2f(p0[e] - mhat); p1[e] = __builtin_amdgcn_exp2f(p1[e] - mhat); s0 += p0[e]; s1 += p1[e]; }
+    lrun += s0 + s1;
+    pf[0] = MLA_PACK(p0, 0); pf[1] = MLA_PACK(p0, 8); pf[2] = MLA_PACK(p1, 0); pf[3] = MLA_PACK(p1, 8);
+}
+__device__ __forceinline__ void pv_blk(const u32x4 (&pf)[4], f32x16& o0, f32x16& o1, LAS const unsigned char* vbase) {
+#pragma unroll
+    for (int ks = 0; ks < 4; ++ks) {
+        const bf16x8 p = __builtin_bit_cast(bf16x8, pf[ks]);
+        { const s16x4 lo = vtr(vbase + ks * 1024), hh = vtr(vbase + ks * 1024 + 512); const bf16x8 vf = {lo[0], lo[1], lo[2], lo[3], hh[0], hh[1], hh[2], hh[3]};
+          o0 = __builtin_amdgcn_mfma_f32_32x32x16_bf16(vf, p, o0, 0, 0, 0); }
+        { const s16x4 lo = vtr(vbase + 4096 + ks * 1024), hh = vtr(vbase + 4096 + ks * 1024 + 512); const bf16x8 vf = {lo[0], lo[1], lo[2], lo[3], hh[0], hh[1], hh[2], hh[3]};
+          o1 = __builtin_amdgcn_mfma_f32_32x32x16_bf16(vf, p, o1, 0, 0, 0); }
+    }
+}
+__device__ __forceinline__ void store_o(bf16_t* op, const f32x16& o0, const f32x16& o1, float inv) {
+#pragma unroll
+    for (int i = 0; i < 4; ++i) {
+        u32x2 w0; w0.x = cvt_pk_bf16(o0[4 * i] * inv, o0[4 * i + 1] * inv); w0.y = cvt_pk_bf16(o0[4 * i + 2] * inv, o0[4 * i + 3] * inv); *(u32x2*)(op + 8 * i) = w0;
+        u32x2 w1; w1.x = cvt_pk_bf16(o1[4 * i] * inv, o1[4 * i + 1] * inv); w1.y = cvt_pk_bf16(o1[4 * i + 2] * inv, o1[4 * i + 3] * inv); *(u32x2*)(op + 32 + 8 * i) = w1;
+    }
+}
 __device__ __forceinline__ void attn_unit(const bf16_t* Qh, const bf16_t* Kh, const bf16_t* Vh, bf16_t* Oh  , int S, int qb, LAS unsigned char* lds, int tid) {
     const int lane = tid & 63, r32 = lane & 31, hi = lane >> 5; const int wid = __builtin_amdgcn_readfirstlane(tid >> 6);
-    const int qrow = qb * 256 + wid * 32 + r32;
+    const int qrow = qb * 512 + wid * 64 + r32;
     const bf16_t* Qw = Qh + (size_t)qrow * 96 + 8 * hi;
-    bf16x8 qf[6];
-#pragma unroll
-    for (int s = 0; s < 6; ++s) qf[s] = *(const bf16x8*)(Qw + 16 * s);
-    const int kc0 = tid, kc1 = tid + 512; const bool has1 = tid < 256;
-    const unsigned kd0 = (unsigned)((kc0 / 12) * KPITCH + (kc0 % 12) * 16), kd1 = (unsigned)((kc1 / 12) * KPITCH + (kc1 % 12) * 16);
+    LAS unsigned char* ql = lds + QOFF + wid * 12288 + lane * 16;
+#pragma unroll
+    for (int s = 0; s < 6; ++s) { *(LAS bf16x8*)(ql + s * 1024) = *(const bf16x8*)(Qw + 16 * s); *(LAS bf16x8*)(ql + (6 + s) * 1024) = *(const bf16x8*)(Qw + 32 * 96 + 16 * s); }
+    const bool has1 = tid < 256; const int kc0 = tid, kc1 = has1 ? tid + 512 : tid;
+    const unsigned kd0 = (unsigned)((kc0 / 12) * KPITCH + (kc0 % 12) * 16);
+    const unsigned kd1 = has1 ? (unsigned)((kc1 / 12) * KPITCH + (kc1 % 12) * 16) : (unsigned)(DUMMY + (tid - 256) * 16);
+    const unsigned kd1n = has1 ? BUF : 0u;
     const unsigned vd = (unsigned)(KBYTES + ((tid & 7) >> 2) * 4096 + (tid >> 3) * 64 + (tid & 3) * 16);
     const u32x4* Kg = (const u32x4*)Kh; const u32x4* Vg = (const u32x4*)Vh;
     const int NT = S >> 6;
-    u32x4 ka = Kg[kc0], kb = has1 ? Kg[kc1] : (u32x4){0u, 0u, 0u, 0u}, va = Vg[tid];
-    *(LAS u32x4*)(lds + kd0) = ka; if (has1) *(LAS u32x4*)(lds + kd1) = kb; *(LAS u32x4*)(lds + vd) = va;
+    u32x4 ka = Kg[kc0], kb = Kg[kc1], va = Vg[tid];
+    *(LAS u32x4*)(lds + kd0) = ka; *(LAS u32x4*)(lds + kd1) = kb; *(LAS u32x4*)(lds + vd) = va;
     __syncthreads();
-    f32x16 o0 = {}, o1 = {}; float mrun = -INFINITY, lrun = 0.f;
+    f32x16 oa0 = {}, oa1 = {}, ob0 = {}, ob1 = {}; float ma = 0.f, la = 0.f, mb = 0.f, lb = 0.f;
     const unsigned kfo = (unsigned)(r32 * KPITCH + hi * 16);
     const unsigned vb = (unsigned)(KBYTES + ((lane >> 4) & 1) * 32 + (lane & 3) * 8 + (4 * hi + ((lane & 15) >> 2)) * 64);
     for (int t = 0; t < NT; ++t) {
-        const unsigned cur = (unsigned)(t & 1) * BUF, nxt = BUF - cur; const bool more = t + 1 < NT;
-        if (more) { ka = Kg[(size_t)(t + 1) * 768 + kc0]; if (has1) kb = Kg[(size_t)(t + 1) * 768 + kc1]; va = Vg[(size_t)(t + 1) * 512 + tid]; }
-        f32x16 p0 = {}, p1 = {};
-#pragma unroll
-        for (int s = 0; s < 6; ++s) {
-            const bf16x8 a0 = *(const LAS bf16x8*)(lds + cur + kfo + s * 32), a1 = *(const LAS bf16x8*)(lds + cur + kfo + 32 * KPITCH + s * 32);
-            p0 = __builtin_amdgcn_mfma_f32_32x32x16_bf16(a0, qf[s], p0, 0, 0, 0); p1 = __builtin_amdgcn_mfma_f32_32x32x16_bf16(a1, qf[s], p1, 0, 0, 0);
+        const unsigned cur = (unsigned)(t & 1) * BUF, nxt = BUF - cur;
+        const int tn = t + 1 < NT ? t + 1 : t;
+        ka = Kg[(size_t)tn * 768 + kc0]; kb = Kg[(size_t)tn * 768 + kc1]; va = Vg[(size_t)tn * 512 + tid];
+        u32x4 pf[4];
+        {
+            f32x16 p0 = {}, p1 = {};
+#pragma unroll
+            for (int s = 0; s < 6; ++s) {
+                const bf16x8 a0 = *(const LAS bf16x8*)(lds + cur + kfo + s * 32), a1 = *(const LAS bf16x8*)(lds + cur + kfo + 32 * KPITCH + s * 32);
+                const bf16x8 q = *(const LAS bf16x8*)(ql + s * 1024);
+                p0 = __builtin_amdgcn_mfma_f32_32x32x16_bf16(a0, q, p0, 0, 0, 0); p1 = __builtin_amdgcn_mfma_f32_32x32x16_bf16(a1, q, p1, 0, 0, 0);
+            }
+            softmax_blk(p0, p1, oa0, oa1, ma, la, pf, t == 0);
+            pv_blk(pf, oa0, oa1, lds + cur + vb);
         }
-        float rm = fmaxf(p0[0], p1[0]);
-#pragma unroll
-        for (int e = 1; e < 16; ++e) rm = fmaxf(rm, fmaxf(p0[e], p1[e]));
-        rm = swap_max(rm);
-        if (__any(rm > mrun)) { const float mn = fmaxf(mrun, rm); const float al = __builtin_amdgcn_exp2f(mrun - mn); mrun = mn; lrun *= al;
-#pragma unroll
-            for (int e = 0; e < 16; ++e) { o0[e] *= al; o1[e] *= al; } }
-        float rs = 0.f;
-#pragma unroll
-        for (int e = 0; e < 16; ++e) { p0[e] = __builtin_amdgcn_exp2f(p0[e] - mrun); p1[e] = __builtin_amdgcn_exp2f(p1[e] - mrun); rs += p0[e] + p1[e]; }
-        lrun += rs;
-#pragma unroll
-        for (int ks = 0; ks < 4; ++ks) {
-            u32x4 pw;
-            if (ks < 2) { const int b = 8 * ks; pw.x = cvt_pk_bf16(p0[b], p0[b + 1]); pw.y = cvt_pk_bf16(p0[b + 2], p0[b + 3]); pw.z = cvt_pk_bf16(p0[b + 4], p0[b + 5]); pw.w = cvt_pk_bf16(p0[b + 6], p0[b + 7]); }
-            else { const int b = 8 * (ks - 2); pw.x = cvt_pk_bf16(p1[b], p1[b + 1]); pw.y = cvt_pk_bf16(p1[b + 2], p1[b + 3]); pw.z = cvt_pk_bf16(p1[b + 4], p1[b + 5]); pw.w = cvt_pk_bf16(p1[b + 6], p1[b + 7]); }
-            const bf16x8 pf = __builtin_bit_cast(bf16x8, pw);
-            { const s16x4 lo = vtr(lds + cur + vb + ks * 1024), hh = vtr(lds + cur + vb + ks * 1024 + 512); const bf16x8 vf = {lo[0], lo[1], lo[2], lo[3], hh[0], hh[1], hh[2], hh[3]};
-              o0 = __builtin_amdgcn_mfma_f32_32x32x16_bf16(vf, pf, o0, 0, 0, 0); }
-            { const s16x4 lo = vtr(lds + cur + vb + 4096 + ks * 1024), hh = vtr(lds + cur + vb + 4096 + ks * 1024 + 512); const bf16x8 vf = {lo[0], lo[1], lo[2], lo[3], hh[0], hh[1], hh[2], hh[3]};
-              o1 = __builtin_amdgcn_mfma_f32_32x32x16_bf16(vf, pf, o1, 0, 0, 0); }
+        __builtin_amdgcn_sched_barrier(0);
+        {
+            f32x16 p0 = {}, p1 = {};
+#pragma unroll
+            for (int s = 0; s < 6; ++s) {
+                const bf16x8 a0 = *(const LAS bf16x8*)(lds + cur + kfo + s * 32), a1 = *(const LAS bf16x8*)(lds + cur + kfo + 32 * KPITCH + s * 32);
+                const bf16x8 q = *(const LAS bf16x8*)(ql + (6 + s) * 1024);
+                p0 = __builtin_amdgcn_mfma_f32_32x32x16_bf16(a0, q, p0, 0, 0, 0); p1 = __builtin_amdgcn_mfma_f32_32x32x16_bf16(a1, q, p1, 0, 0, 0);
+            }
+            softmax_blk(p0, p1, ob0, ob1, mb, lb, pf, t == 0);
+            pv_blk(pf, ob0, ob1, lds + cur + vb);
         }
-        if (more) { *(LAS u32x4*)(lds + nxt + kd0) = ka; if (has1) *(LAS u32x4*)(lds + nxt + kd1) = kb; *(LAS u32x4*)(lds + nxt + vd) = va; }
+        *(LAS u32x4*)(lds + nxt + kd0) = ka; *(LAS u32x4*)(lds + (has1 ? nxt : 0u) + kd1) = kb; *(LAS u32x4*)(lds + nxt + vd) = va;
         __syncthreads();
     }
-    const float inv = 1.0f / swap_add(lrun);
     bf16_t* op = Oh + (size_t)qrow * D + 4 * hi;
-#pragma unroll
-    for (int i = 0; i < 4; ++i) {
-        u32x2 w0; w0.x = cvt_pk_bf16(o0[4 * i] * inv, o0[4 * i + 1] * inv); w0.y = cvt_pk_bf16(o0[4 * i + 2] * inv, o0[4 * i + 3] * inv); *(u32x2*)(op + 8 * i) = w0;
-        u32x2 w1; w1.x = cvt_pk_bf16(o1[4 * i] * inv, o1[4 * i + 1] * inv); w1.y = cvt_pk_bf16(o1[4 * i + 2] * inv, o1[4 * i + 3] * inv); *(u32x2*)(op + 32 + 8 * i) = w1;
-    }
-}
+    store_o(op, oa0, oa1, 1.0f / swap_add(la));
+    store_o(op + 32 * D, ob0, ob1, 1.0f / swap_add(lb));
+}
+#undef SGB
 }
 
 #define XB_TMO      128
@@ -535,7 +581,7 @@
     LAS unsigned char* lds = (LAS unsigned char*)lds_raw;
     const int wave0 = __builtin_amdgcn_readfirstlane(threadIdx.x >> 6);
 #if MEGA
-    volatile LAS unsigned* bst = (volatile LAS unsigned*)(lds + 131072 + 352);
+    volatile LAS unsigned* bst = (volatile LAS unsigned*)(lds + LDS_BYTES - 16);
     if (threadIdx.x < 2) bst[threadIdx.x] = 0u;
     __syncthreads();
     XcdBarrier xbar = xcd_barrier_post((unsigned*)args.ws + 4096, bst, (int)threadIdx.x);
@@ -551,7 +597,7 @@
     float* MOD = (float*)(ws + WS_MOD); float* ROPE = (float*)(ws + WS_ROPE); float* RSTD = (float*)(ws + WS_RSTD);
     bf16_t* Hb = (bf16_t*)(ws + WS_H); bf16_t* Zb = (bf16_t*)(ws + WS_Z); bf16_t* Qb = (bf16_t*)(ws + WS_Q); bf16_t* KFb = (bf16_t*)(ws + WS_KF); bf16_t* Vb = (bf16_t*)(ws + WS_V);
     bf16_t* OAb = (bf16_t*)(ws + WS_OA); bf16_t* OBb = (bf16_t*)(ws + WS_OB); float* OGb = (float*)(ws + WS_OG); float* LSEb = (float*)(ws + WS_LSE);
-    float* Tb = (float*)(ws + WS_T); bf16_t* MGb = (bf16_t*)(ws + WS_MERGED); bf16_t* UPb = (bf16_t*)(ws + WS_UP); bf16_t* ACTb = (bf16_t*)(ws + WS_ACT);
+    bf16_t* Tb = (bf16_t*)(ws + WS_T); bf16_t* MGb = (bf16_t*)(ws + WS_MERGED); bf16_t* X1b = (bf16_t*)(ws + WS_OA); bf16_t* UPb = (bf16_t*)(ws + WS_UP); bf16_t* ACTb = (bf16_t*)(ws + WS_ACT);
     bool sync_after = true;
         if (ph == 0) {
             if (bx < 96) {
@@ -619,9 +665,9 @@
             else if (k == 4) { g = pg8::Gemm{Zb + 384, Wukv_t, CH, 2048, 256, ZLD}; E.kind = 2; E.KF = KFb; E.V = Vb; }
             else if (k == 6) { g = pg8::Gemm{OAb, Pa_t, CH, 1024, 1024, 1024}; E.kind = 3; }
             else if (k == 7) { g = pg8::Gemm{OBb, Pb_t, CH, 1024, 256, 256}; E.kind = 4; E.O = MGb; }
-            else if (k == 8) { g = pg8::Gemm{MGb, Wout_t, CH, 1024, 1024, 1024}; E.kind = 5; E.base = P.x; E.out = P.out; E.goff = 2048; }
+            else if (k == 8) { g = pg8::Gemm{MGb, Wout_t, CH, 1024, 1024, 1024}; E.kind = 5; E.base = P.x; E.out = P.out; E.goff = 2048; E.rmode = 0; E.x1 = X1b; }
             else if (k == 10) { g = pg8::Gemm{Hb, Wup_t, CH, NUP, 1024, 1024}; E.kind = 0; E.O = UPb; E.ldc = NUP; E.sig_pn = 1 << 30; }
-            else if (k == 12) { g = pg8::Gemm{ACTb, Wdown_t, CH, 1024, DFF, DFF}; E.kind = 5; E.base = P.out; E.out = P.out; E.goff = 5120; }
+            else if (k == 12) { g = pg8::Gemm{ACTb, Wdown_t, CH, 1024, DFF, DFF}; E.kind = 5; E.base = P.out; E.out = P.out; E.goff = 5120; E.rmode = 1; E.x1 = X1b; }
             else is_gemm = false;
             if (is_gemm) { pg8::StaticOrder S; S.init(g.M, g.N, G, bx); pg8::gemm_phase(lds, g, S, E, tid); }
             else if (k == 0) {
@@ -657,45 +703,45 @@
                     const f32x4 a0 = *(const f32x4*)p0 * w0 + *(const f32x4*)p1 * w1 + *(const f32x4*)p2 * w2;
                     const f32x4 a1 = *(const f32x4*)(p0 + 4) * w0 + *(const f32x4*)(p1 + 4) * w1 + *(const f32x4*)(p2 + 4) * w2;
                     *(u32x4*)(OBb + (size_t)row * 256 + j * 64 + d8) = pg8::pack8(a0, a1); }
-                const int nqb = P.S >> 8, nunits = P.nseq * 16 * nqb;
+                const int nqb = P.S >> 9, nunits = P.nseq * 16 * nqb;
                 for (int uidx = vcu; uidx < nunits; uidx += G) { const int pair = uidx / nqb, qb = uidx - pair * nqb; const int seq = pair >> 4, head = pair & 15;
                     const size_t hb = (size_t)pair << P.Sshift;
                     mla::attn_unit(Qb + hb * 96, KFb + hb * 96, Vb + hb * 64, OAb + ((size_t)seq << P.Sshift) * D + head * 64, P.S, qb, lds, tid); }
             } else if (k == 9) {
                 for (int m = gw; m < CH; m += NGW) { const float* md = MOD + (size_t)(P.seqbase + (m >> P.Sshift)) * 6144;
-                    norm_mod_row(P.out + (size_t)m * D, Hb + (size_t)m * D, args.in[15], md + 4096, md + 3072, lane); }
+                    norm_mod_row16(X1b + (size_t)m * D, Hb + (size_t)m * D, args.in[15], md + 4096, md + 3072, lane); }
             } else if (k == 11) {
-                if (tid < 352) {
-                    const int f0 = tid * 8; float w0[8], w1[8], w2[8], cb[8];
-#pragma unroll
-                    for (int e = 0; e < 8; ++e) { w0[e] = args.in[17][f0 + e]; w1[e] = args.in[17][DFF + f0 + e]; w2[e] = args.in[17][2 * DFF + f0 + e]; cb[e] = args.in[18][f0 + e]; }
-                    for (int blk = vcu; blk < CH / 64; blk += G) {
-                        const int r0 = blk * 64; const int pos0 = r0 & (P.S - 1);
-                        const bf16_t* up = UPb + (size_t)r0 * NUP + f0;
-                        u32x4 prev = (u32x4){0u, 0u, 0u, 0u}; if (pos0 > 0) prev = *(const u32x4*)(up - NUP);
-                        u32x4 curv = *(const u32x4*)up;
-#pragma unroll 4
-                        for (int i = 0; i < 64; ++i) {
-                            u32x4 nxt = (u32x4){0u, 0u, 0u, 0u}; if (pos0 + i + 1 < P.S) nxt = *(const u32x4*)(up + (size_t)(i + 1) * NUP);
-                            const u32x4 gv = *(const u32x4*)(up + (size_t)i * NUP + DFF);
-                            float r[8];
-#pragma unroll
-                            for (int q = 0; q < 4; ++q) {
-                                const float pl = bflo(prev[q]), ph_ = bfhi(prev[q]), cl = bflo(curv[q]), chh = bfhi(curv[q]), nl = bflo(nxt[q]), nh = bfhi(nxt[q]);
-                                const float xl = cb[2 * q] + w0[2 * q] * pl + w1[2 * q] * cl + w2[2 * q] * nl, xh = cb[2 * q + 1] + w0[2 * q + 1] * ph_ + w1[2 * q + 1] * chh + w2[2 * q + 1] * nh;
-                                const float yl = 0.7978845608028654f * (xl + 0.044715f * xl * xl * xl), yh = 0.7978845608028654f * (xh + 0.044715f * xh * xh * xh);
-                                r[2 * q] = xl * sigmoidf_(2.0f * yl) * bflo(gv[q]); r[2 * q + 1] = xh * sigmoidf_(2.0f * yh) * bfhi(gv[q]);
-                            }
-                            u32x4 o; o.x = cvt_pk_bf16(r[0], r[1]); o.y = cvt_pk_bf16(r[2], r[3]); o.z = cvt_pk_bf16(r[4], r[5]); o.w = cvt_pk_bf16(r[6], r[7]);
-                            *(u32x4*)(ACTb + (size_t)(r0 + i) * DFF + f0) = o;
-                            prev = curv; curv = nxt;
+                for (int it = bx * 512 + tid; it < (CH / 16) * 352; it += G * 512) {
+                    const int rb = it / 352, f0 = (it - rb * 352) * 8; const int r0 = rb * 16, pos0 = r0 & (P.S - 1);
+                    float w0[8], w1[8], w2[8], cb[8];
+                    { const f32x4* wp = (const f32x4*)(args.in[17] + f0); const f32x4 a0 = wp[0], a1 = wp[1], b0 = wp[DFF / 4], b1 = wp[DFF / 4 + 1], c0 = wp[2 * DFF / 4], c1 = wp[2 * DFF / 4 + 1];
+                      const f32x4* bp = (const f32x4*)(args.in[18] + f0); const f32x4 d0 = bp[0], d1 = bp[1];
+#pragma unroll
+                      for (int e = 0; e < 4; ++e) { w0[e] = a0[e]; w0[4 + e] = a1[e]; w1[e] = b0[e]; w1[4 + e] = b1[e]; w2[e] = c0[e]; w2[4 + e] = c1[e]; cb[e] = d0[e]; cb[4 + e] = d1[e]; } }
+                    const bf16_t* up = UPb + (size_t)r0 * NUP + f0;
+                    u32x4 uu[18], gg[16];
+                    uu[0] = (u32x4){0u, 0u, 0u, 0u}; if (pos0 > 0) uu[0] = *(const u32x4*)(up - NUP);
+#pragma unroll
+                    for (int i = 0; i < 16; ++i) { uu[i + 1] = *(const u32x4*)(up + (size_t)i * NUP); gg[i] = *(const u32x4*)(up + (size_t)i * NUP + DFF); }
+                    uu[17] = (u32x4){0u, 0u, 0u, 0u}; if (pos0 + 16 < P.S) uu[17] = *(const u32x4*)(up + (size_t)16 * NUP);
+#pragma unroll
+                    for (int i = 0; i < 16; ++i) {
+                        float r[8];
+#pragma unroll
+                        for (int q = 0; q < 4; ++q) {
+                            const float pl = bflo(uu[i][q]), ph_ = bfhi(uu[i][q]), cl = bflo(uu[i + 1][q]), chh = bfhi(uu[i + 1][q]), nl = bflo(uu[i + 2][q]), nh = bfhi(uu[i + 2][q]);
+                            const float xl = cb[2 * q] + w0[2 * q] * pl + w1[2 * q] * cl + w2[2 * q] * nl, xh = cb[2 * q + 1] + w0[2 * q + 1] * ph_ + w1[2 * q + 1] * chh + w2[2 * q + 1] * nh;
+                            const float yl = 0.7978845608028654f * (xl + 0.044715f * xl * xl * xl), yh = 0.7978845608028654f * (xh + 0.044715f * xh * xh * xh);
+                            r[2 * q] = xl * sigmoidf_(2.0f * yl) * bflo(gg[i][q]); r[2 * q + 1] = xh * sigmoidf_(2.0f * yh) * bfhi(gg[i][q]);
                         }
+                        u32x4 o; o.x = cvt_pk_bf16(r[0], r[1]); o.y = cvt_pk_bf16(r[2], r[3]); o.z = cvt_pk_bf16(r[4], r[5]); o.w = cvt_pk_bf16(r[6], r[7]);
+                        *(u32x4*)(ACTb + (size_t)(r0 + i) * DFF + f0) = o;
                     }
                 }
             }
         }
 #if MEGA
-        if (sync_after && ph + 1 < args.ph_hi) { if (ph == 0) cg::this_grid().sync(); else xcd_barrier(xbar, tid); }
+        if (sync_after && ph + 1 < args.ph_hi) { if (ph == 0) cg::this_grid().sync(); else xcd_barrier(xbar, wave0 * 64 + (int)__builtin_amdgcn_mbcnt_hi(~0u, __builtin_amdgcn_mbcnt_lo(~0u, 0u))); }
 #else
         (void)sync_after;
 #endif
```
